# Kernel optimization log

Hardware: AMD Instinct MI355X
Metric: run time of the kernel (lower is better)

The kernel has to match this reference:

```python
"""Hybrid diffusion / flow-matching backbone layer over latent tokens (parallel head groups).

Inputs:
  x     (BATCH, SEQ, D_MODEL)      noisy latent tokens, flattened grid t -> (t // GRID_W, t % GRID_W)
  c     (BATCH, D_MODEL)           per-sample conditioning (timestep + pooled condition)
  ctx   (BATCH, CTX_LEN, D_MODEL)  context tokens (un-noised prefix of the same trunk)
  c_ctx (D_MODEL,)                 learned constant conditioning vector for context tokens
  plus per-layer parameters stacked over a leading DEPTH axis.
Output:
  (BATCH, SEQ, D_MODEL) latent stream after DEPTH layers.

Each layer: adaLN-modulated sandwich-normed token-mixing sub-layer whose mixing width is split into
(a) bidirectional multi-scale retention heads (chunkwise recurrent form, one scan per direction,
    latent scans start from the context's final state of that direction) and
(b) FNet-style Fourier channel groups (real part of the 2-D DFT over positions x group channels),
concatenated into one output projection; then an adaLN-modulated sandwich-normed gated ConvFFN.
"""
import jax, jax.numpy as jnp
from jax import lax

D_MODEL = 1024
BATCH = 16
SEQ = 4096
DEPTH = 1

CTX_LEN = 256
GRID_W = 64
RET_W = D_MODEL // 2
RET_HEADS = 4
RET_HEAD_DIM = RET_W // RET_HEADS
FOURIER_W = D_MODEL - RET_W
FOURIER_GROUPS = 4
FOURIER_GROUP_DIM = FOURIER_W // FOURIER_GROUPS
MIX_W = RET_W + FOURIER_W
IN_W = 4 * RET_W + FOURIER_W
D_FF = ((8 * D_MODEL // 3 + 127) // 128) * 128
CONV_WIDTH = 3
CHUNK = 128
ROPE_BASE = 10000.0
NORM_EPS = 1e-6
N_MOD = 6


def rms_norm(x, g):
    xf = x.astype(jnp.float32)
    xf = xf * lax.rsqrt(jnp.mean(xf * xf, axis=-1, keepdims=True) + NORM_EPS)
    return xf.astype(x.dtype) * g


def modulate(h, shift, scale):
    return h * (1 + scale) + shift


def adaln(cond, w, b):
    return jnp.split(jax.nn.silu(cond) @ w + b, N_MOD, axis=-1)


def split_heads(t):
    bsz, length, _ = t.shape
    return t.reshape(bsz, length, RET_HEADS, RET_HEAD_DIM).transpose(0, 2, 1, 3).astype(jnp.float32)


def axial_rope(length):
    t = jnp.arange(length)
    row = (t // GRID_W).astype(jnp.float32)
    col = (t % GRID_W).astype(jnp.float32)
    n_freq = RET_HEAD_DIM // 4
    freqs = ROPE_BASE ** (-jnp.arange(n_freq, dtype=jnp.float32) / n_freq)
    ang = jnp.concatenate([row[:, None] * freqs, col[:, None] * freqs], axis=-1)
    return jnp.cos(ang), jnp.sin(ang)


def apply_rope(t, cos, sin):
    half = RET_HEAD_DIM // 2
    t1, t2 = t[..., :half], t[..., half:]
    return jnp.concatenate([t1 * cos - t2 * sin, t1 * sin + t2 * cos], axis=-1)


def retention_scan(q, k, v, log_gamma, init_state, strict):
    """Chunkwise-recurrent retention in one direction.
    q, k (B,H,L,dk), v (B,H,L,dv) float32; log_gamma (H,); init_state (B,H,dk,dv) is the state
    decayed to the position just before the first token. strict=True excludes the diagonal."""
    bsz, heads, length, dk = q.shape
    dv = v.shape[-1]
    n_chunks = length // CHUNK
    pos = jnp.arange(CHUNK, dtype=jnp.float32)
    diff = pos[:, None] - pos[None, :]
    mask = diff > 0 if strict else diff >= 0
    dmask = jnp.where(mask[None], jnp.exp(jnp.where(mask, diff, 0.0)[None] * log_gamma[:, None, None]), 0.0)
    qc = q.reshape(bsz, heads, n_chunks, CHUNK, dk)
    kc = k.reshape(bsz, heads, n_chunks, CHUNK, dk)
    vc = v.reshape(bsz, heads, n_chunks, CHUNK, dv)
    scores = jnp.einsum('bhncd,bhnmd->bhncm', qc, kc) * dmask[:, None]
    intra = jnp.einsum('bhncm,bhnme->bhnce', scores, vc)
    zeta = jnp.exp((CHUNK - 1 - pos)[None, :] * log_gamma[:, None])
    xi = jnp.exp((pos + 1)[None, :] * log_gamma[:, None])
    kv = jnp.einsum('bhnmd,bhnme->nbhde', kc * zeta[None, :, None, :, None], vc)
    chunk_decay = jnp.exp(CHUNK * log_gamma)[None, :, None, None]

    def step(state, kv_i):
        return state * chunk_decay + kv_i, state

    _, prev = lax.scan(step, init_state, kv)
    cross = jnp.einsum('bhncd,nbhde->bhnce', qc * xi[None, :, None, :, None], prev)
    return (intra + cross).reshape(bsz, heads, length, dv)


def context_states(h_ctx, w_in, lg_f, lg_b):
    """Final retention states of the context sequence for both directions (context tokens only)."""
    kv = h_ctx @ w_in[:, RET_W:3 * RET_W]
    k, v = jnp.split(kv, 2, axis=-1)
    k = split_heads(k) * RET_HEAD_DIM ** -0.5
    v = split_heads(v)
    length = k.shape[2]
    m = jnp.arange(length, dtype=jnp.float32)
    w_f = jnp.exp((length - 1 - m)[None, :] * lg_f[:, None])
    w_b = jnp.exp(m[None, :] * lg_b[:, None])
    s_f = jnp.einsum('bhld,hl,bhle->bhde', k, w_f, v)
    s_b = jnp.einsum('bhld,hl,bhle->bhde', k, w_b, v)
    return s_f, s_b


def fourier_mix(f):
    bsz, length, _ = f.shape
    fg = f.reshape(bsz, length, FOURIER_GROUPS, FOURIER_GROUP_DIM).astype(jnp.float32)
    out = jnp.fft.fft2(fg, axes=(1, 3), norm="ortho").real
    return out.reshape(bsz, length, FOURIER_W).astype(f.dtype)


def token_mixer(h, w_in, w_out, lg_f, lg_b, init_f, init_b, rope):
    proj = h @ w_in
    q, k, v, g, f = jnp.split(proj, [RET_W, 2 * RET_W, 3 * RET_W, 4 * RET_W], axis=-1)
    q = split_heads(q)
    k = split_heads(k) * RET_HEAD_DIM ** -0.5
    v = split_heads(v)
    if rope is not None:
        q = apply_rope(q, *rope)
        k = apply_rope(k, *rope)
    o_f = retention_scan(q, k, v, lg_f, init_f, strict=False)
    flip = lambda t: jnp.flip(t, axis=2)
    o_b = flip(retention_scan(flip(q), flip(k), flip(v), lg_b, init_b, strict=True))
    o = o_f + o_b
    o = o * lax.rsqrt(jnp.mean(o * o, axis=-1, keepdims=True) + NORM_EPS)
    bsz, length = h.shape[0], h.shape[1]
    o = o.transpose(0, 2, 1, 3).reshape(bsz, length, RET_W).astype(h.dtype)
    ret = o * jax.nn.silu(g)
    return jnp.concatenate([ret, fourier_mix(f)], axis=-1) @ w_out


def conv_ffn(h, w_up, conv_w, conv_b, w_down, rows):
    bsz, length, _ = h.shape
    u = (h @ w_up).reshape(bsz, rows, length // rows, 2 * D_FF)
    up = jnp.pad(u, ((0, 0), (0, 0), (1, 1), (0, 0)))
    u = up[:, :, :-2] * conv_w[0] + up[:, :, 1:-1] * conv_w[1] + up[:, :, 2:] * conv_w[2] + conv_b
    a, b = jnp.split(u.reshape(bsz, length, 2 * D_FF), 2, axis=-1)
    return (jax.nn.silu(a) * b) @ w_down


def setup_inputs(seed: int = 0) -> dict:
    key = jax.random.key(seed)
    ks = jax.random.split(key, 20)
    nrm = lambda k, shape, s: jax.random.normal(k, shape, jnp.float32) * s
    base = 1.0 - 2.0 ** (-5.0 - jnp.arange(RET_HEADS, dtype=jnp.float32))
    logit = jnp.log(base / (1.0 - base))
    return {
        "x": nrm(ks[0], (BATCH, SEQ, D_MODEL), 1.0),
        "c": nrm(ks[1], (BATCH, D_MODEL), 1.0),
        "ctx": nrm(ks[2], (BATCH, CTX_LEN, D_MODEL), 1.0),
        "c_ctx": nrm(ks[3], (D_MODEL,), 1.0),
        "w_ada": nrm(ks[4], (DEPTH, D_MODEL, N_MOD * D_MODEL), D_MODEL ** -0.5),
        "b_ada": nrm(ks[5], (DEPTH, N_MOD * D_MODEL), 0.02),
        "g_mix_pre": 1.0 + nrm(ks[6], (DEPTH, D_MODEL), 0.05),
        "g_mix_post": 1.0 + nrm(ks[7], (DEPTH, D_MODEL), 0.05),
        "g_ffn_pre": 1.0 + nrm(ks[8], (DEPTH, D_MODEL), 0.05),
        "g_ffn_post": 1.0 + nrm(ks[9], (DEPTH, D_MODEL), 0.05),
        "w_in": nrm(ks[10], (DEPTH, D_MODEL, IN_W), D_MODEL ** -0.5),
        "ret_decay_fwd": logit[None] + nrm(ks[11], (DEPTH, RET_HEADS), 0.1),
        "ret_decay_bwd": logit[None] + nrm(ks[12], (DEPTH, RET_HEADS), 0.1),
        "w_out": nrm(ks[13], (DEPTH, MIX_W, D_MODEL), MIX_W ** -0.5),
        "w_up": nrm(ks[14], (DEPTH, D_MODEL, 2 * D_FF), D_MODEL ** -0.5),
        "conv_w": nrm(ks[15], (DEPTH, CONV_WIDTH, 2 * D_FF), CONV_WIDTH ** -0.5),
        "conv_b": nrm(ks[16], (DEPTH, 2 * D_FF), 0.02),
        "w_down": nrm(ks[17], (DEPTH, D_FF, D_MODEL), D_FF ** -0.5),
    }


def reference(x, c, ctx, c_ctx, w_ada, b_ada, g_mix_pre, g_mix_post, g_ffn_pre, g_ffn_post,
              w_in, ret_decay_fwd, ret_decay_bwd, w_out, w_up, conv_w, conv_b, w_down):
    seq_len = x.shape[1]
    rows = seq_len // GRID_W
    rope = axial_rope(seq_len)
    ctx_s = ctx
    for layer in range(DEPTH):
        lg_f = jax.nn.log_sigmoid(ret_decay_fwd[layer].astype(jnp.float32))
        lg_b = jax.nn.log_sigmoid(ret_decay_bwd[layer].astype(jnp.float32))
        sh_a, sc_a, gt_a, sh_f, sc_f, gt_f = [m[:, None, :] for m in adaln(c, w_ada[layer], b_ada[layer])]
        csh_a, csc_a, cgt_a, csh_f, csc_f, cgt_f = adaln(c_ctx, w_ada[layer], b_ada[layer])
        h_ctx = modulate(rms_norm(ctx_s, g_mix_pre[layer]), csh_a, csc_a)
        s_f, s_b = context_states(h_ctx, w_in[layer], lg_f, lg_b)
        h_lat = modulate(rms_norm(x, g_mix_pre[layer]), sh_a, sc_a)
        mix = token_mixer(h_lat, w_in[layer], w_out[layer], lg_f, lg_b, s_f, s_b, rope)
        x = x + gt_a * rms_norm(mix, g_mix_post[layer])
        h_ffn = modulate(rms_norm(x, g_ffn_pre[layer]), sh_f, sc_f)
        ffn = conv_ffn(h_ffn, w_up[layer], conv_w[layer], conv_b[layer], w_down[layer], rows)
        x = x + gt_f * rms_norm(ffn, g_ffn_post[layer])
        if layer + 1 < DEPTH:
            zero = jnp.zeros_like(s_f)
            mix_c = token_mixer(h_ctx, w_in[layer], w_out[layer], lg_f, lg_b, zero, zero, None)
            ctx_s = ctx_s + cgt_a * rms_norm(mix_c, g_mix_post[layer])
            h_cffn = modulate(rms_norm(ctx_s, g_ffn_pre[layer]), csh_f, csc_f)
            ffn_c = conv_ffn(h_cffn, w_up[layer], conv_w[layer], conv_b[layer], w_down[layer], 1)
            ctx_s = ctx_s + cgt_f * rms_norm(ffn_c, g_ffn_post[layer])
    return x
```

## Files before the change

kernel.hip:

```cpp
#include <hip/hip_runtime.h>
#include <cstdio>
#include <cstdint>
namespace pg8 {
#define PG8_LAS __attribute__((address_space(3)))
typedef unsigned short bf16_t;
typedef short bf16x8 __attribute__((ext_vector_type(8)));
typedef float f32x4 __attribute__((ext_vector_type(4)));
typedef unsigned u32x4 __attribute__((ext_vector_type(4)));
constexpr int BM = 256, BK = 64, HALF = 128, HTB = HALF * BK * 2  , STAGE_BYTES = 8 * HTB, NXCD = 8, WGM = 8;

__host__ __device__ __forceinline__ int lds_byte(int r, int c) { const int st = (r >> 4) * 2 + (c >> 5), rr = r & 15, cc = c & 31, ob = rr * 64 + cc * 2; return st * 1024 + (ob ^ (((ob >> 9) & 1) << 5)); }
__host__ __device__ __forceinline__ void stage_rc(int b, int& R, int& C) { const int st = b / 1024, sb = b % 1024, swz = sb ^ (((sb >> 9) & 1) << 5); R = (st >> 1) * 16 + swz / 64; C = (st & 1) * 32 + (swz % 64) / 2; }
__host__ __device__ __forceinline__ int perm32(int rho) { const int n = rho >> 4, i = rho & 15; return 8 * (i >> 2) + 4 * n + (i & 3); }

struct Unit { int pm, pn; };
struct Gemm { const bf16_t* A; const bf16_t* Bt; int M, N, K; };

struct StaticOrder {
    int nM, nN, nwg, G, c, wgm;
    __host__ __device__ void init(int M, int N, int G_, int c_, int wgm_ = 4) { nM = M / BM; nN = N / BM; nwg = nM * nN; G = G_; c = c_; wgm = wgm_; }
    __host__ __device__ bool next(int i, Unit& u) const {
        const long L = (long)i * G + c; if (L >= nwg) return false;
        int wgid = (int)L; { const int q = nwg / NXCD, r = nwg % NXCD, xcd = wgid % NXCD, off = wgid / NXCD; wgid = (xcd < r ? xcd * (q + 1) : r * (q + 1) + (xcd - r) * q) + off; }
        const int nig = wgm * nN, gid = wgid / nig, fm = gid * wgm, gsz = (nM - fm) < wgm ? (nM - fm) : wgm;
        u.pm = fm + ((wgid % nig) % gsz); u.pn = (wgid % nig) / gsz; return true;
    }
    __device__ __forceinline__ void a_ready(const Unit&) const {}
    __device__ __forceinline__ void done(const Unit&) const {}
};

__device__ __forceinline__ unsigned cvt_pk_bf16(float lo, float hi) { unsigned r; asm volatile("v_cvt_pk_bf16_f32 %0, %1, %2" : "=v"(r) : "v"(lo), "v"(hi)); return r; }
struct EpiF32 {
    static constexpr bool PERM = false, AFTER_DRAIN = false, PERMA = false, HAS_PREFETCH = false;
    float* C; int ldc;
    __device__ __forceinline__ void operator()(const f32x4 (&acc)[2][2][4][2], const Unit& u, int wr, int wc, int fr, int fq) const {
        const int row0 = u.pm * BM + wr * 64 + fr, col0 = u.pn * BM + wc * 32 + 4 * fq;
#pragma unroll
        for (int ai = 0; ai < 2; ++ai)
#pragma unroll
            for (int m = 0; m < 4; ++m) { float* rowp = C + (size_t)(row0 + ai * HALF + m * 16) * ldc + col0;
#pragma unroll
                for (int bj = 0; bj < 2; ++bj)
#pragma unroll
                    for (int n = 0; n < 2; ++n) *(f32x4*)(rowp + bj * HALF + n * 16) = acc[ai][bj][m][n]; }
    }
};
struct EpiBf16 {
    static constexpr bool PERM = true, AFTER_DRAIN = false, PERMA = false, HAS_PREFETCH = false;
    bf16_t* O; int ldc;
    __device__ __forceinline__ void operator()(const f32x4 (&acc)[2][2][4][2], const Unit& u, int wr, int wc, int fr, int fq) const {
        const int row0 = u.pm * BM + wr * 64 + fr; const int col0 = u.pn * BM + wc * 32 + 8 * fq;
#pragma unroll
        for (int ai = 0; ai < 2; ++ai)
#pragma unroll
            for (int m = 0; m < 4; ++m) { bf16_t* rowp = O + (size_t)(row0 + ai * HALF + m * 16) * ldc + col0;
#pragma unroll
                for (int bj = 0; bj < 2; ++bj) { const f32x4 v0 = acc[ai][bj][m][0], v1 = acc[ai][bj][m][1];
                    u32x4 w; w.x = cvt_pk_bf16(v0[0], v0[1]); w.y = cvt_pk_bf16(v0[2], v0[3]); w.z = cvt_pk_bf16(v1[0], v1[1]); w.w = cvt_pk_bf16(v1[2], v1[3]);
                    *(u32x4*)(rowp + bj * HALF) = w; } }
    }
};

struct EpiInProj {
    static constexpr bool PERM = true, AFTER_DRAIN = false, PERMA = false, HAS_PREFETCH = false;
    bf16_t* O; int mode;
    __device__ __forceinline__ void store8(bf16_t* p, f32x4 v0, f32x4 v1) const {
        u32x4 w; w.x = cvt_pk_bf16(v0[0], v0[1]); w.y = cvt_pk_bf16(v0[2], v0[3]); w.z = cvt_pk_bf16(v1[0], v1[1]); w.w = cvt_pk_bf16(v1[2], v1[3]); *(u32x4*)p = w; }
    __device__ __forceinline__ void operator()(const f32x4 (&acc)[2][2][4][2], const Unit& u, int wr, int wc, int fr, int fq) const {
        const float KS = 0.08838834764831845f;
        constexpr size_t NHc = 4, SEQc = 4096, DHc = 128, LCc = 256, QKVG_T = (size_t)16 * NHc * SEQc * DHc;
        size_t base, bjstep; int pitch;
        if (mode == 0) {
            if (u.pn < 8) { base = (size_t)(u.pn >> 1) * QKVG_T + (((size_t)(u.pm >> 4) * NHc + 2 * (u.pn & 1)) * SEQc + (size_t)(u.pm & 15) * BM) * DHc; bjstep = SEQc * DHc; pitch = (int)DHc; }
            else { base = 4 * QKVG_T + (((((size_t)(u.pm >> 4) * 4 + 2 * (u.pn - 8)) * 8 + 2 * wc + (fq >> 1)) * SEQc + (size_t)(u.pm & 15) * BM) * 16 + 8 * (fq & 1)) - (size_t)(wc * 32 + 8 * fq);
                   bjstep = (size_t)8 * SEQc * 16; pitch = 16; }
        } else { base = (size_t)(u.pn >> 1) * (16 * NHc * LCc * DHc) + (((size_t)u.pm * NHc + 2 * (u.pn & 1)) * LCc) * DHc; bjstep = LCc * DHc; pitch = (int)DHc; }
        bf16_t* Ob = O + base + wc * 32 + 8 * fq;
        const int rl0 = wr * 64 + fr;
        if (mode == 0 && u.pn < 4) {
            int fqo = fq; asm volatile("" : "+v"(fqo));
            f32x4 rv;
#pragma unroll
            for (int j = 0; j < 4; ++j) rv[j] = exp2f(-(float)(16 * (wc & 1) + 4 * fqo + j) * (13.287712379549449f / 32.f)) * 0.15915494309189535f;
            const float ks = (u.pn >= 2) ? KS : 1.f;
            if (wc < 2) {
#pragma unroll
                for (int ai = 0; ai < 2; ++ai) { const float pos = (float)((4 * u.pm + 2 * ai + wr) & 63); f32x4 cs, sn;
#pragma unroll
                    for (int j = 0; j < 4; ++j) { const float a = pos * rv[j]; cs[j] = __builtin_amdgcn_cosf(a) * ks; sn[j] = __builtin_amdgcn_sinf(a) * ks; }
#pragma unroll
                    for (int m = 0; m < 4; ++m) { bf16_t* rowp = Ob + (size_t)(rl0 + ai * HALF + m * 16) * pitch;
#pragma unroll
                        for (int bj = 0; bj < 2; ++bj) { const f32x4 t1 = acc[ai][bj][m][0], t2 = acc[ai][bj][m][1]; store8(rowp + bj * bjstep, t1 * cs - t2 * sn, t1 * sn + t2 * cs); } }
                    asm volatile("" ::: "memory"); }
            } else {
#pragma unroll
                for (int m = 0; m < 4; ++m) { const float pos = (float)(16 * m + fr); f32x4 cs, sn;
#pragma unroll
                    for (int j = 0; j < 4; ++j) { const float a = pos * rv[j]; cs[j] = __builtin_amdgcn_cosf(a) * ks; sn[j] = __builtin_amdgcn_sinf(a) * ks; }
#pragma unroll
                    for (int ai = 0; ai < 2; ++ai) { bf16_t* rowp = Ob + (size_t)(rl0 + ai * HALF + m * 16) * pitch;
#pragma unroll
                        for (int bj = 0; bj < 2; ++bj) { const f32x4 t1 = acc[ai][bj][m][0], t2 = acc[ai][bj][m][1]; store8(rowp + bj * bjstep, t1 * cs - t2 * sn, t1 * sn + t2 * cs); } }
                    asm volatile("" ::: "memory"); }
            }
        } else {
            const float sc = (mode == 1 && u.pn < 2) ? KS : 1.f;
#pragma unroll
            for (int ai = 0; ai < 2; ++ai)
#pragma unroll
                for (int m = 0; m < 4; ++m) { bf16_t* rowp = Ob + (size_t)(rl0 + ai * HALF + m * 16) * pitch;
#pragma unroll
                    for (int bj = 0; bj < 2; ++bj) store8(rowp + bj * bjstep, acc[ai][bj][m][0] * sc, acc[ai][bj][m][1] * sc); }
        }
    }
};
__device__ __forceinline__ f32x4 dpp_shr1(f32x4 v) { f32x4 r;
#pragma unroll
    for (int j = 0; j < 4; ++j) { const float x = v[j]; r[j] = __int_as_float(__builtin_amdgcn_update_dpp(0, __float_as_int(x), 0x111, 0xf, 0xf, true)); }
    return r; }
__device__ __forceinline__ f32x4 dpp_shl1(f32x4 v) { f32x4 r;
#pragma unroll
    for (int j = 0; j < 4; ++j) { const float x = v[j]; r[j] = __int_as_float(__builtin_amdgcn_update_dpp(0, __float_as_int(x), 0x101, 0xf, 0xf, true)); }
    return r; }
struct EpiUp {
    static constexpr bool PERM = true, AFTER_DRAIN = false, PERMA = true, HAS_PREFETCH = true;
    bf16_t* O; const float* cw; const float* cb;
    typedef float f32x2 __attribute__((ext_vector_type(2)));
    typedef unsigned u32x2 __attribute__((ext_vector_type(2)));
    static constexpr int CONV_LDS = STAGE_BYTES;
    __device__ __forceinline__ void prefetch(PG8_LAS unsigned char* lds, const Unit& u, int wid, int lane, int ui) const {
        if (wid < 4) { const int q = wid * 64 + lane, vec = q >> 5, part = q & 31; constexpr int NUPc = 5632, DFFc = 2816;
            const float* src = ((vec & 3) == 3 ? cb : cw + (vec & 3) * NUPc) + (vec >> 2) * DFFc + u.pn * HALF + part * 4;
            __builtin_amdgcn_global_load_lds((const unsigned*)src, (PG8_LAS unsigned*)(lds + CONV_LDS + (ui & 1) * 4096 + wid * 1024), 16, 0, 0); }
    }
    static __device__ __forceinline__ f32x2 fma2(f32x2 a, f32x2 b, f32x2 c) { return __builtin_elementwise_fma(a, b, c); }
    __device__ __forceinline__ void run(const f32x4 (&acc)[2][2][4][2], const Unit& u, int wr, int wc, int fr, int fq, PG8_LAS unsigned char* lds, int ui) const {
        constexpr int DFFc = 2816;
        const float SA = -1.4426950408889634f, SB = -0.6931471805599453f;
        u32x2 keep[2][4];
#pragma unroll
        for (int n = 0; n < 2; ++n) {
            const PG8_LAS f32x4* cv = (const PG8_LAS f32x4*)(lds + CONV_LDS + (ui & 1) * 4096 + (wc * 32 + 8 * fq + 4 * n) * 4);
            const f32x4 wa0 = cv[0] * SA, wa1 = cv[32] * SA, wa2 = cv[64] * SA, ba = cv[96] * SA;
            const f32x4 wb0 = cv[128] * SB, wb1 = cv[160] * SB, wb2 = cv[192] * SB, bb = cv[224] * SB;
#pragma unroll
            for (int ai = 0; ai < 2; ++ai) {
                bf16_t* rowp = O + (size_t)(u.pm * BM + ai * HALF + wr * 64 + 4 * fr) * DFFc + (u.pn * HALF + wc * 32 + 8 * fq);
                const f32x4 pa = dpp_shr1(acc[ai][0][3][n]), pb = dpp_shr1(acc[ai][1][3][n]), na = dpp_shl1(acc[ai][0][0][n]), nb = dpp_shl1(acc[ai][1][0][n]);
#pragma unroll
                for (int m = 0; m < 4; ++m) {
                    const f32x4 ap = (m == 0) ? pa : acc[ai][0][m == 0 ? 0 : m - 1][n], bp = (m == 0) ? pb : acc[ai][1][m == 0 ? 0 : m - 1][n];
                    const f32x4 an = (m == 3) ? na : acc[ai][0][m == 3 ? 3 : m + 1][n], bn = (m == 3) ? nb : acc[ai][1][m == 3 ? 3 : m + 1][n];
                    const f32x4 ac = acc[ai][0][m][n], bc = acc[ai][1][m][n];
                    f32x2 alo = fma2(wa1.lo, ac.lo, ba.lo), ahi = fma2(wa1.hi, ac.hi, ba.hi), blo = fma2(wb1.lo, bc.lo, bb.lo), bhi = fma2(wb1.hi, bc.hi, bb.hi);
                    alo = fma2(wa0.lo, ap.lo, alo); ahi = fma2(wa0.hi, ap.hi, ahi); blo = fma2(wb0.lo, bp.lo, blo); bhi = fma2(wb0.hi, bp.hi, bhi);
                    alo = fma2(wa2.lo, an.lo, alo); ahi = fma2(wa2.hi, an.hi, ahi); blo = fma2(wb2.lo, bn.lo, blo); bhi = fma2(wb2.hi, bn.hi, bhi);
                    f32x2 elo, ehi; elo.x = __builtin_amdgcn_exp2f(alo.x); elo.y = __builtin_amdgcn_exp2f(alo.y); ehi.x = __builtin_amdgcn_exp2f(ahi.x); ehi.y = __builtin_amdgcn_exp2f(ahi.y);
                    elo = elo + 1.f; ehi = ehi + 1.f;
                    f32x2 rlo, rhi; rlo.x = __builtin_amdgcn_rcpf(elo.x); rlo.y = __builtin_amdgcn_rcpf(elo.y); rhi.x = __builtin_amdgcn_rcpf(ehi.x); rhi.y = __builtin_amdgcn_rcpf(ehi.y);
                    const f32x2 olo = (alo * blo) * rlo, ohi = (ahi * bhi) * rhi;
                    u32x2 w; w.x = cvt_pk_bf16(olo.x, olo.y); w.y = cvt_pk_bf16(ohi.x, ohi.y);
                    if (n == 0) keep[ai][m] = w;
                    else { u32x4 w4; w4.x = keep[ai][m].x; w4.y = keep[ai][m].y; w4.z = w.x; w4.w = w.y; *(u32x4*)(rowp + (size_t)m * DFFc) = w4; }
                }
                asm volatile("" ::: "memory");
            }
        }
    }
};
template <class Epi, class Sched, bool ALIGN_EPI = false, bool SP2 = false>
__device__ __forceinline__ void gemm_phase(PG8_LAS unsigned char* lds, const Gemm g, const Sched& S, const Epi& E) {
    int tid_o = threadIdx.x; asm volatile("" : "+v"(tid_o));
    const int tid = tid_o, wid = __builtin_amdgcn_readfirstlane(tid >> 6), lane = tid & 63, wr = wid >> 2, wc = wid & 3, fr = lane & 15, fq = lane >> 4;
    const int K = g.K, nt = K / BK;
    unsigned voffA[2], voffB[2];
#pragma unroll
    for (int i = 0; i < 2; ++i) { int R, C; stage_rc(tid * 16 + i * 8192, R, C); const int Rb = Epi::PERM ? ((R & ~31) + perm32(R & 31)) : R;
        const int Ra = Epi::PERMA ? ((R & ~63) | ((R & 15) << 2) | ((R >> 4) & 3)) : R;
        voffA[i] = (unsigned)(Ra * K + C) * 2u; voffB[i] = (unsigned)(Rb * K + C) * 2u; }
    const size_t kstep = (size_t)(BK * 2);
    const size_t hstep = (size_t)HALF * K * 2;
    const size_t tstep = 2 * hstep;
    const unsigned ldsw = (unsigned)wid * 1024u;
    const int aoff = lds_byte(wr * 64 + fr, fq * 8), boff = lds_byte(wc * 32 + fr, fq * 8);
#define PG8_SA(b, h) (((b) * 2 + (h)) * HTB)
#define PG8_SB(b, h) ((4 + (b) * 2 + (h)) * HTB)
#define PG8_STAGE(bufoff, gbase, voff) do { _Pragma("unroll") for (int _i = 0; _i < 2; ++_i) \
        __builtin_amdgcn_global_load_lds((const unsigned*)((const char*)(gbase) + (voff)[_i]), (PG8_LAS unsigned*)(lds + (bufoff) + ldsw + _i * 8192), 16, 0, 0); } while (0)
#define PG8_LDA(dst, b, h) do { _Pragma("unroll") for (int m = 0; m < 4; ++m) _Pragma("unroll") for (int k = 0; k < 2; ++k) dst[m][k] = *(const PG8_LAS bf16x8*)(lds + PG8_SA(b, h) + aoff + m * 2048 + k * 1024); } while (0)
#define PG8_LDB(dst, b, h) do { _Pragma("unroll") for (int n = 0; n < 2; ++n) _Pragma("unroll") for (int k = 0; k < 2; ++k) dst[n][k] = *(const PG8_LAS bf16x8*)(lds + PG8_SB(b, h) + boff + n * 2048 + k * 1024); } while (0)
#define PG8_MMA(ai, bj, At, Bt) do { __builtin_amdgcn_s_setprio(1); _Pragma("unroll") for (int m = 0; m < 4; ++m) _Pragma("unroll") for (int n = 0; n < 2; ++n) _Pragma("unroll") for (int k = 0; k < 2; ++k) \
        acc[ai][bj][m][n] = __builtin_amdgcn_mfma_f32_16x16x32_bf16(Bt[n][k], At[m][k], acc[ai][bj][m][n], 0, 0, 0); __builtin_amdgcn_s_setprio(0); } while (0)
#define PG8_WAIT_V(n) asm volatile("s_waitcnt vmcnt(" #n ")" ::: "memory")
#define PG8_WAIT_L(n) asm volatile("s_waitcnt lgkmcnt(" #n ")" ::: "memory")
#define PG8_BAR __builtin_amdgcn_s_barrier()
#define PG8_SCHED __builtin_amdgcn_sched_barrier(0)
    Unit cur, nxt; int ui = 0;
    if (!S.next(0, cur)) return;
    f32x4 acc[2][2][4][2];
#pragma unroll
    for (int a = 0; a < 2; ++a)
#pragma unroll
        for (int b = 0; b < 2; ++b)
#pragma unroll
            for (int m = 0; m < 4; ++m)
#pragma unroll
                for (int n = 0; n < 2; ++n) acc[a][b][m][n] = (f32x4){0.f, 0.f, 0.f, 0.f};
    bf16x8 At[4][2], B0[2][2], B1[2][2];
    const char* cA = (const char*)g.A + (size_t)cur.pm * tstep; const char* cB = (const char*)g.Bt + (size_t)cur.pn * tstep;
    S.a_ready(cur);
    if constexpr (Epi::HAS_PREFETCH) E.prefetch(lds, cur, wid, lane, ui);
    if constexpr (SP2) {
        PG8_STAGE(PG8_SB(0, 0), cB, voffB); PG8_STAGE(PG8_SB(0, 1), cB + hstep, voffB); PG8_STAGE(PG8_SA(0, 0), cA, voffA); PG8_STAGE(PG8_SA(0, 1), cA + hstep, voffA);
        if (wr == 1) PG8_BAR;
        PG8_WAIT_V(2); PG8_BAR;
        PG8_STAGE(PG8_SB(1, 0), cB + kstep, voffB); PG8_STAGE(PG8_SA(1, 0), cA + kstep, voffA); PG8_STAGE(PG8_SB(1, 1), cB + hstep + kstep, voffB);
        PG8_WAIT_V(6); PG8_BAR;
    } else {
        PG8_STAGE(PG8_SB(0, 0), cB, voffB); PG8_STAGE(PG8_SA(0, 0), cA, voffA); PG8_STAGE(PG8_SB(0, 1), cB + hstep, voffB); PG8_STAGE(PG8_SA(0, 1), cA + hstep, voffA);
        if (wr == 1) PG8_BAR;
        PG8_WAIT_V(4); PG8_BAR;
        PG8_STAGE(PG8_SB(1, 0), cB + kstep, voffB); PG8_STAGE(PG8_SA(1, 0), cA + kstep, voffA); PG8_STAGE(PG8_SB(1, 1), cB + hstep + kstep, voffB);
        PG8_WAIT_V(6); PG8_BAR;
    }
    for (;;) {
        const bool has_next = S.next(ui + 1, nxt);
        const char* nA = has_next ? (const char*)g.A + (size_t)nxt.pm * tstep : cA; const char* nB = has_next ? (const char*)g.Bt + (size_t)nxt.pn * tstep : cB;
        for (int t = 0; t < nt; t += 2) {
            const bool last = (t == nt - 2);
            const char* a1 = cA + (size_t)(t + 1) * kstep;
            const char* a2 = last ? nA : cA + (size_t)(t + 2) * kstep; const char* b2 = last ? nB : cB + (size_t)(t + 2) * kstep;
            const char* a3 = a2 + kstep; const char* b3 = b2 + kstep;
            if (last && has_next) S.a_ready(nxt);
            if constexpr (SP2) {
            PG8_LDB(B0, 0, 0); PG8_LDB(B1, 0, 1); PG8_SCHED; PG8_LDA(At, 0, 0); PG8_STAGE(PG8_SA(1, 1), a1 + hstep, voffA);
            PG8_WAIT_V(8); PG8_WAIT_L(0); PG8_BAR; PG8_MMA(0, 0, At, B0); PG8_MMA(0, 1, At, B1); PG8_BAR; PG8_SCHED;
            PG8_LDA(At, 0, 1); PG8_STAGE(PG8_SB(0, 0), b2, voffB); PG8_STAGE(PG8_SB(0, 1), b2 + hstep, voffB); PG8_STAGE(PG8_SA(0, 0), a2, voffA);
            PG8_WAIT_V(8); PG8_WAIT_L(0); PG8_BAR; PG8_MMA(1, 0, At, B0); PG8_MMA(1, 1, At, B1); PG8_BAR; PG8_SCHED;
            PG8_LDB(B0, 1, 0); PG8_LDB(B1, 1, 1); PG8_SCHED; PG8_LDA(At, 1, 0); PG8_STAGE(PG8_SA(0, 1), a2 + hstep, voffA);
            PG8_WAIT_V(8); PG8_WAIT_L(0); PG8_BAR; PG8_MMA(0, 0, At, B0); PG8_MMA(0, 1, At, B1); PG8_BAR; PG8_SCHED;
            PG8_LDA(At, 1, 1); PG8_STAGE(PG8_SB(1, 0), b3, voffB); PG8_STAGE(PG8_SB(1, 1), b3 + hstep, voffB); PG8_STAGE(PG8_SA(1, 0), a3, voffA);
            PG8_WAIT_V(8); PG8_WAIT_L(0); PG8_BAR; PG8_MMA(1, 0, At, B0); PG8_MMA(1, 1, At, B1); PG8_BAR; PG8_SCHED;
            } else {
            PG8_LDB(B0, 0, 0); PG8_SCHED; PG8_LDA(At, 0, 0); PG8_STAGE(PG8_SA(1, 1), a1 + hstep, voffA);
            PG8_WAIT_L(8); PG8_BAR; PG8_WAIT_L(0); PG8_MMA(0, 0, At, B0); PG8_BAR; PG8_SCHED;
            PG8_LDB(B1, 0, 1); PG8_STAGE(PG8_SB(0, 0), b2, voffB);
            PG8_BAR; PG8_WAIT_L(0); PG8_MMA(0, 1, At, B1); PG8_BAR;
            PG8_LDA(At, 0, 1); PG8_STAGE(PG8_SA(0, 0), a2, voffA);
            PG8_BAR; PG8_WAIT_L(0); PG8_MMA(1, 0, At, B0); PG8_BAR; PG8_SCHED;
            PG8_STAGE(PG8_SB(0, 1), b2 + hstep, voffB);
            PG8_WAIT_V(6); PG8_BAR; PG8_MMA(1, 1, At, B1); PG8_BAR;
            PG8_LDB(B0, 1, 0); PG8_SCHED; PG8_LDA(At, 1, 0); PG8_STAGE(PG8_SA(0, 1), a2 + hstep, voffA);
            PG8_WAIT_L(8); PG8_BAR; PG8_WAIT_L(0); PG8_MMA(0, 0, At, B0); PG8_BAR; PG8_SCHED;
            PG8_LDB(B1, 1, 1); PG8_STAGE(PG8_SB(1, 0), b3, voffB);
            PG8_BAR; PG8_WAIT_L(0); PG8_MMA(0, 1, At, B1); PG8_BAR;
            PG8_LDA(At, 1, 1); PG8_STAGE(PG8_SA(1, 0), a3, voffA);
            PG8_BAR; PG8_WAIT_L(0); PG8_MMA(1, 0, At, B0); PG8_BAR; PG8_SCHED;
            PG8_STAGE(PG8_SB(1, 1), b3 + hstep, voffB);
            PG8_WAIT_V(6); PG8_BAR; PG8_MMA(1, 1, At, B1); PG8_BAR;
            }
        }
        if constexpr (ALIGN_EPI) { if (wr == 0) PG8_BAR; }
        if constexpr (Epi::HAS_PREFETCH) { E.run(acc, cur, wr, wc, fr, fq, lds, ui); S.done(cur); }
        else if constexpr (!Epi::AFTER_DRAIN) { E(acc, cur, wr, wc, fr, fq); S.done(cur); }
        if (!has_next) break;
#pragma unroll
        for (int a = 0; a < 2; ++a)
#pragma unroll
            for (int b = 0; b < 2; ++b)
#pragma unroll
                for (int m = 0; m < 4; ++m)
#pragma unroll
                    for (int n = 0; n < 2; ++n) acc[a][b][m][n] = (f32x4){0.f, 0.f, 0.f, 0.f};
        cur = nxt; cA = nA; cB = nB; ++ui;
        if constexpr (Epi::HAS_PREFETCH) E.prefetch(lds, cur, wid, lane, ui);
        if constexpr (ALIGN_EPI) { if (wr == 1) PG8_BAR; }
    }
    PG8_WAIT_V(0);
    if constexpr (!ALIGN_EPI) { if (wr == 0) PG8_BAR; }
    PG8_BAR;
    if constexpr (Epi::AFTER_DRAIN) { E.fused(acc, cur, wr, wc, fr, fq, lds, wid, lane); S.done(cur); }
#undef PG8_SA
#undef PG8_SB
#undef PG8_STAGE
#undef PG8_LDA
#undef PG8_LDB
#undef PG8_MMA
#undef PG8_WAIT_V
#undef PG8_WAIT_L
#undef PG8_BAR
#undef PG8_SCHED
}
}

#include <hip/hip_cooperative_groups.h>
namespace cg = cooperative_groups;
#ifndef MK_ONE_LAUNCH
#define MK_ONE_LAUNCH 1
#endif
#ifndef WGM_G1
#define WGM_G1 4
#endif
#ifndef WGM_G2
#define WGM_G2 4
#endif
#ifndef WGM_G3
#define WGM_G3 4
#endif
#ifndef WGM_G4
#define WGM_G4 4
#endif
constexpr int NWAVES = 8, NTHR = 512;
constexpr int NB = 16, SEQ = 4096, D = 1024, M = NB * SEQ, LCTX = 256, MCTX = NB * LCTX, NH = 4, DH = 128, RETW = 512, INW = 2560, DFF = 2816, NUP = 5632, NMOD = 6144;
constexpr float NORM_EPS = 1e-6f;
constexpr size_t MiB = 1u << 20;
constexpr size_t WS_CTL = 0, CTL_ZERO_BYTES = 1 * MiB;
constexpr size_t WS_TG2 = 256 * 1024;
constexpr size_t WS_TM = 384 * 1024;
constexpr size_t WS_MODP = 1 * MiB;
constexpr size_t WS_WIN = 5 * MiB, WS_WOUT = 10 * MiB, WS_WUP = 12 * MiB, WS_WDN = 23 * MiB;
constexpr size_t WS_SCTX = 29 * MiB;
constexpr size_t WS_HCTX = 38 * MiB, WS_CKV = 46 * MiB;
constexpr size_t WS_H = 64 * MiB;
constexpr size_t WS_PROJ = 192 * MiB;
constexpr size_t WS_MIXOUT = 192 * MiB;
constexpr size_t WS_ACT = 544 * MiB;
constexpr size_t WS_FFN = 320 * MiB;
constexpr size_t WS_X1B = 896 * MiB;
constexpr size_t QKVG_T = (size_t)NB * NH * SEQ * DH;
constexpr size_t PROJ_Y = 4 * QKVG_T;
constexpr size_t CKV_T = (size_t)NB * NH * LCTX * DH;
constexpr size_t WS_END = 1024 * MiB;
constexpr int LDS_BYTES = 147456;

#define LAS __attribute__((address_space(3)))
typedef unsigned short bf16;
typedef unsigned v4u __attribute__((ext_vector_type(4)));
typedef unsigned v2u __attribute__((ext_vector_type(2)));
typedef float f32x4 __attribute__((ext_vector_type(4)));
__device__ __forceinline__ unsigned f2bf(float f) { unsigned u = __builtin_bit_cast(unsigned, f); return (u + 0x7fffu + ((u >> 16) & 1u)) >> 16; }
__device__ __forceinline__ unsigned pk2(float lo, float hi) { unsigned r; asm("v_cvt_pk_bf16_f32 %0, %1, %2" : "=v"(r) : "v"(lo), "v"(hi)); return r; }
__device__ __forceinline__ float bf2f(unsigned short b) { return __builtin_bit_cast(float, ((unsigned)b) << 16); }
__device__ __forceinline__ float bflo(unsigned w) { return __builtin_bit_cast(float, w << 16); }
__device__ __forceinline__ float bfhi(unsigned w) { return __builtin_bit_cast(float, w & 0xffff0000u); }
__device__ __forceinline__ float silu_f(float x) { return x / (1.f + __expf(-x)); }
__device__ __forceinline__ float wave_sum(float v) {
#pragma unroll
    for (int o = 1; o < 64; o <<= 1) v += __shfl_xor(v, o);
    return v;
}

struct Args { const float* in[18]; float* out; unsigned char* ws; int ph_lo, ph_hi; };
struct Frame {
    unsigned char* lds; int tid, lane, wave, vcu, G;
    const float *x, *c, *ctx, *c_ctx, *w_ada, *b_ada, *g_mix_pre, *g_mix_post, *g_ffn_pre, *g_ffn_post, *w_in, *dec_f, *dec_b, *w_out, *w_up, *conv_w, *conv_b, *w_down;
    float* out; unsigned char* ws;
};

template <int MODE>
__device__ __forceinline__ void p0_transpose_item(const float* W, int K, int N, int nblk, bf16* WT, float* scr, int item, int lane) {
    const int kb = item / nblk, nb = item % nblk, k0 = 64 * kb, n0 = 32 * nb;
    int sc = n0 + (lane & 31);
    if (MODE == 1 && sc < 1024) { const int lc = sc & 127; sc = (sc & ~127) + 64 * ((lc >> 2) & 1) + 16 * (lc >> 5) + 4 * ((lc >> 3) & 3) + (lc & 3); }
    if (MODE == 2) { const int tcn = sc & 255; sc = (tcn >> 7) * 2816 + 128 * (sc >> 8) + (tcn & 127); }
    float wl[32];
#pragma unroll
    for (int i = 0; i < 32; ++i) { const int kk = 2 * i + (lane >> 5); int kr = k0 + kk;
        if (MODE == 3 && kr >= 512 && (kr & 127) > 64) kr = (kr & ~127) + 192 - (kr & 127);
        wl[i] = W[(size_t)kr * N + sc]; }
#pragma unroll
    for (int i = 0; i < 32; ++i) { const int kk = 2 * i + (lane >> 5); scr[kk * 33 + (lane & 31)] = wl[i]; }
    asm volatile("s_waitcnt lgkmcnt(0)" ::: "memory");
    const int c = lane & 7;
#pragma unroll
    for (int j = 0; j < 4; ++j) { const int n = (lane >> 3) + 8 * j; const float* s = scr + (8 * c) * 33 + n;
        v4u o; o.x = pk2(s[0 * 33], s[1 * 33]); o.y = pk2(s[2 * 33], s[3 * 33]); o.z = pk2(s[4 * 33], s[5 * 33]); o.w = pk2(s[6 * 33], s[7 * 33]);
        *(v4u*)(WT + (size_t)(n0 + n) * K + k0 + 8 * c) = o; }
    asm volatile("s_waitcnt lgkmcnt(0)" ::: "memory");
}

__device__ __forceinline__ void ph_prep_w(Frame& F) {
    __syncthreads();
    float* scr = (float*)(F.lds + F.wave * 16384);
    const int gw = F.vcu * NWAVES + F.wave, NGW = F.G * NWAVES;
    constexpr int I_IN = (D / 64) * (2048 / 32), I_OUT = (D / 64) * (D / 32), I_UP = (D / 64) * (NUP / 32), I_DN = (DFF / 64) * (D / 32);
    for (int it = gw; it < I_IN; it += NGW) p0_transpose_item<1>(F.w_in, D, INW, 64, (bf16*)(F.ws + WS_WIN), scr, it, F.lane);
    __syncthreads();
    {
        float* Wl = (float*)F.lds; float* tc = Wl + 16 * 128; float* ts = tc + 128;
        if (F.tid < 128) { tc[F.tid] = __builtin_amdgcn_cosf((float)F.tid * (1.f / 128.f)); ts[F.tid] = __builtin_amdgcn_sinf((float)F.tid * (1.f / 128.f)); }
        bf16* WT = (bf16*)(F.ws + WS_WIN);
        const float fsc = 0.0013810679320049757f;
        for (int it = blockIdx.x; it < 64 * 4; it += F.G) {
            const int kb = it >> 2, g = it & 3;
            __syncthreads();
            { float wq[4];
#pragma unroll
              for (int q = 0; q < 4; ++q) { const int i = F.tid + NTHR * q; wq[q] = F.w_in[(size_t)(kb * 16 + (i >> 7)) * INW + 2048 + g * 128 + (i & 127)]; }
#pragma unroll
              for (int q = 0; q < 4; ++q) Wl[F.tid + NTHR * q] = wq[q]; }
            __syncthreads();
            const int o = F.tid & 127, kq = F.tid >> 7, p = o >> 1, part = o & 1;
            float a0 = 0.f, a1 = 0.f, a2 = 0.f, a3 = 0.f;
            for (int c = 0; c < 128; ++c) {
                const int ix = (c * p) & 127;
                float cf = part ? -ts[ix] : tc[ix];
                if (p == 0 && part) cf = tc[(64 * c) & 127];
                a0 += Wl[(4 * kq + 0) * 128 + c] * cf; a1 += Wl[(4 * kq + 1) * 128 + c] * cf; a2 += Wl[(4 * kq + 2) * 128 + c] * cf; a3 += Wl[(4 * kq + 3) * 128 + c] * cf;
            }
            v2u w; w.x = pk2(a0 * fsc, a1 * fsc); w.y = pk2(a2 * fsc, a3 * fsc);
            *(v2u*)(WT + (size_t)(2048 + g * 128 + o) * D + kb * 16 + 4 * kq) = w;
        }
    }
    __syncthreads();
}
__device__ __forceinline__ void ph_prep_wrest(Frame& F, int gw, int NGW) {
    __syncthreads();
    float* scr = (float*)(F.lds + F.wave * 16384);
    constexpr int I_OUT = (D / 64) * (D / 32), I_UP = (D / 64) * (NUP / 32), I_DN = (DFF / 64) * (D / 32);
    for (int it = gw; it < I_OUT + I_UP + I_DN; it += NGW) {
        int r = it;
        if (r < I_OUT) { p0_transpose_item<3>(F.w_out, D, D, D / 32, (bf16*)(F.ws + WS_WOUT), scr, r, F.lane); continue; } r -= I_OUT;
        if (r < I_UP) { p0_transpose_item<2>(F.w_up, D, NUP, NUP / 32, (bf16*)(F.ws + WS_WUP), scr, r, F.lane); continue; } r -= I_UP;
        p0_transpose_item<0>(F.w_down, DFF, D, D / 32, (bf16*)(F.ws + WS_WDN), scr, r, F.lane);
    }
    __syncthreads();
}
__device__ __forceinline__ void ph_prep_ada(Frame& F) {
    __syncthreads();
    float* sil = (float*)F.lds;
    float* red = (float*)(F.lds + 16384);
    float* modp = (float*)(F.ws + WS_MODP);
    for (int it = blockIdx.x; it < 24 * 8; it += F.G) {
        const int jc = it % 24, kc = it / 24;
        const int col = jc * 256 + (F.tid & 255), kh = F.tid >> 8;
        float wv[64];
#pragma unroll
        for (int j = 0; j < 64; ++j) wv[j] = F.w_ada[(size_t)(kc * 128 + kh * 64 + j) * NMOD + col];
        { float cv[5];
#pragma unroll
          for (int q = 0; q < 5; ++q) { const int i = F.tid + NTHR * q, r = i >> 7, kk = i & 127; cv[q] = (i < 17 * 128) ? ((r < 16) ? F.c[r * D + kc * 128 + kk] : F.c_ctx[kc * 128 + kk]) : 0.f; }
#pragma unroll
          for (int q = 0; q < 5; ++q) { const int i = F.tid + NTHR * q; if (i < 17 * 128) sil[i] = silu_f(cv[q]); } }
        __syncthreads();
        float acc[17];
#pragma unroll
        for (int r = 0; r < 17; ++r) acc[r] = 0.f;
#pragma unroll
        for (int j = 0; j < 64; ++j) { const float w = wv[j];
#pragma unroll
            for (int r = 0; r < 17; ++r) acc[r] += sil[r * 128 + kh * 64 + j] * w; }
        if (kh == 1) {
#pragma unroll
            for (int r = 0; r < 17; ++r) red[r * 256 + (F.tid & 255)] = acc[r]; }
        __syncthreads();
        if (kh == 0) {
#pragma unroll
            for (int r = 0; r < 17; ++r) modp[(size_t)(kc * 17 + r) * NMOD + col] = acc[r] + red[r * 256 + (F.tid & 255)]; }
        __syncthreads();
    }
}
__device__ __forceinline__ float mod_val(const Frame& F, int mr, int ch, int col) {
    const float* modp = (const float*)(F.ws + WS_MODP); const int j = ch * D + col; float s = F.b_ada[j];
#pragma unroll
    for (int kc = 0; kc < 8; ++kc) s += modp[(size_t)(kc * 17 + mr) * NMOD + j];
    return s;
}
__device__ __forceinline__ void ph_norm1(Frame& F) {
    float* vA = (float*)F.lds; float* vB = vA + D; float* vAc = vB + D; float* vBc = vAc + D;
    for (int grp = blockIdx.x; grp < M / 256; grp += F.G) {
        const int mr = grp / 16;
        __syncthreads();
        for (int col = F.tid; col < D; col += NTHR) { const float gp = F.g_mix_pre[col];
            vA[col] = gp * (1.f + mod_val(F, mr, 1, col)); vB[col] = mod_val(F, mr, 0, col);
            vAc[col] = gp * (1.f + mod_val(F, 16, 1, col)); vBc[col] = mod_val(F, 16, 0, col); }
        __syncthreads();
        for (int r = 2 * F.wave; r < 256 + 16; r += 2 * NWAVES) {
            const bool is_ctx = r >= 256;
            const float* src = is_ctx ? F.ctx + ((size_t)grp * 16 + (r - 256)) * D : F.x + ((size_t)grp * 256 + r) * D;
            bf16* dst = is_ctx ? (bf16*)(F.ws + WS_HCTX) + ((size_t)grp * 16 + (r - 256)) * D : (bf16*)(F.ws + WS_H) + ((size_t)grp * 256 + r) * D;
            const float* pa = is_ctx ? vAc : vA; const float* pb = is_ctx ? vBc : vB;
            f32x4 v[2][4]; float ss[2];
#pragma unroll
            for (int q = 0; q < 2; ++q) { const f32x4* xr = (const f32x4*)(src + (size_t)q * D) + F.lane;
#pragma unroll
                for (int j = 0; j < 4; ++j) v[q][j] = xr[64 * j]; }
#pragma unroll
            for (int q = 0; q < 2; ++q) { ss[q] = 0.f;
#pragma unroll
                for (int j = 0; j < 4; ++j) ss[q] += (v[q][j].x * v[q][j].x + v[q][j].y * v[q][j].y) + (v[q][j].z * v[q][j].z + v[q][j].w * v[q][j].w); }
#pragma unroll
            for (int q = 0; q < 2; ++q) { const float rstd = rsqrtf(wave_sum(ss[q]) * (1.f / D) + NORM_EPS);
                unsigned long long* o8 = (unsigned long long*)(dst + (size_t)q * D) + F.lane;
#pragma unroll
                for (int j = 0; j < 4; ++j) { const int c0 = 4 * F.lane + 256 * j; const f32x4 a = *(const f32x4*)(pa + c0), b = *(const f32x4*)(pb + c0);
                    const f32x4 h = v[q][j] * rstd * a + b;
                    o8[64 * j] = (unsigned long long)pk2(h.x, h.y) | ((unsigned long long)pk2(h.z, h.w) << 32); } }
        }
    }
}
__device__ __forceinline__ float log_gamma(const float* dec, int h) { const float xv = dec[h]; return -log1pf(expf(-xv)); }
constexpr size_t WS_ST = 512 * MiB;
typedef short s16x4 __attribute__((ext_vector_type(4)));
typedef short bf16x8 __attribute__((ext_vector_type(8)));
#define RET_KP 272
#define RET_VP 144
__device__ __forceinline__ bf16x8 tr2(LAS unsigned char* a0, LAS unsigned char* a1) {
    const s16x4 lo = __builtin_amdgcn_ds_read_tr16_b64_v4i16((LAS s16x4*)a0), hi = __builtin_amdgcn_ds_read_tr16_b64_v4i16((LAS s16x4*)a1);
    return __builtin_shufflevector(lo, hi, 0, 1, 2, 3, 4, 5, 6, 7);
}
__device__ __forceinline__ v4u scale8(v4u w, float z) {
    v4u o;
#pragma unroll
    for (int j = 0; j < 4; ++j) o[j] = pk2(bflo(w[j]) * z, bfhi(w[j]) * z);
    return o;
}
__device__ __forceinline__ int r1_sw(int row) { return ((row & 3) << 1) | (((row >> 3) & 1) << 3); }
__device__ __forceinline__ void ph_ret_states(Frame& F, LAS unsigned char* L, int ch) {
    const bf16* proj = (const bf16*)(F.ws + WS_PROJ); const bf16* ckv = (const bf16*)(F.ws + WS_CKV); bf16* ST = (bf16*)(F.ws + WS_ST);
    const int w = F.wave, l = F.lane, fq = l >> 4, g = l >> 4, q = (l & 15) >> 2, p = l & 3, wd = w >> 2, we = w & 3;
    constexpr int TILEB = 128 * 256, BUFB = 2 * TILEB;
    {
        const int dir = ch & 1, h = (ch >> 1) & 3, b = ch >> 3;
        const float l2 = log_gamma(dir ? F.dec_b : F.dec_f, h) * 1.4426950408889634f;
        const float cd = exp2f(128.f * l2);
        float zv[4]; int woff[4];
#pragma unroll
        for (int i = 0; i < 4; ++i) { const int qi = F.tid + 512 * i, c = qi >> 4; zv[i] = exp2f((float)(dir ? c : 127 - c) * l2); woff[i] = c * 256 + (((qi & 15) ^ r1_sw(c)) << 4); }
        const int trow = 8 * g + q, tsw = r1_sw(trow);
        int aoff[4], boff[2];
#pragma unroll
        for (int mf = 0; mf < 4; ++mf) aoff[mf] = trow * 256 + ((((8 * wd + 2 * mf) + (p >> 1)) ^ tsw) << 4) + (p & 1) * 8;
#pragma unroll
        for (int nf = 0; nf < 2; ++nf) boff[nf] = trow * 256 + ((((4 * we + 2 * nf) + (p >> 1)) ^ tsw) << 4) + (p & 1) * 8;
        pg8::f32x4 acc[4][2];
#pragma unroll
        for (int mf = 0; mf < 4; ++mf)
#pragma unroll
            for (int nf = 0; nf < 2; ++nf) acc[mf][nf] = (pg8::f32x4){0.f, 0.f, 0.f, 0.f};
        v4u kA[4], vA[4], kB[4], vB[4];
        __syncthreads();
#define R1_SRC(s, kp, vp) do { if ((s) < 2) { const int cchunk = dir ? 1 - (s) : (s); kp = ckv + ((size_t)(b * NH + h) * LCTX + cchunk * 128) * DH; vp = kp + CKV_T; } \
            else { const int n_ = dir ? 31 - ((s) - 2) : (s) - 2; kp = proj + QKVG_T + ((size_t)(b * NH + h) * SEQ + n_ * 128) * DH; vp = kp + QKVG_T; } } while (0)
#define R1_ISSUE(s, kr, vr) do { const bf16* kp_; const bf16* vp_; R1_SRC(s, kp_, vp_); \
            _Pragma("unroll") for (int i = 0; i < 4; ++i) { const int qi = F.tid + 512 * i; kr[i] = *(const v4u*)(kp_ + qi * 8); vr[i] = *(const v4u*)(vp_ + qi * 8); } } while (0)
#define R1_WRITE(s, buf, kr, vr) do { LAS unsigned char* kb_ = L + (buf) * BUFB; LAS unsigned char* vb_ = kb_ + TILEB; \
            _Pragma("unroll") for (int i = 0; i < 4; ++i) { *(LAS v4u*)(kb_ + woff[i]) = kr[i]; *(LAS v4u*)(vb_ + woff[i]) = scale8(vr[i], zv[i]); } } while (0)
#define R1_STEP(s, buf, ST_) do { \
            if (ST_) { const int n = dir ? 31 - ((s) - 2) : (s) - 2; \
                bf16* sp = ST + ((size_t)(((b * NH + h) * 2 + dir) * 32 + n) << 14) + (size_t)(32 * we + (l & 15)) * DH + 64 * wd + 4 * fq; \
                _Pragma("unroll") for (int mf = 0; mf < 4; ++mf) _Pragma("unroll") for (int nf = 0; nf < 2; ++nf) { v2u o; o.x = pk2(acc[mf][nf][0], acc[mf][nf][1]); o.y = pk2(acc[mf][nf][2], acc[mf][nf][3]); *(v2u*)(sp + nf * 16 * DH + mf * 16) = o; } } \
            _Pragma("unroll") for (int mf = 0; mf < 4; ++mf) _Pragma("unroll") for (int nf = 0; nf < 2; ++nf) acc[mf][nf] = acc[mf][nf] * cd; \
            LAS unsigned char* kb = L + (buf) * BUFB; LAS unsigned char* vb = kb + TILEB; \
            _Pragma("unroll") for (int ks = 0; ks < 4; ++ks) { bf16x8 Bv[2]; \
                _Pragma("unroll") for (int nf = 0; nf < 2; ++nf) { LAS unsigned char* va = vb + boff[nf] + ks * 32 * 256; Bv[nf] = tr2(va, va + 4 * 256); } \
                _Pragma("unroll") for (int mf = 0; mf < 4; ++mf) { LAS unsigned char* ka = kb + aoff[mf] + ks * 32 * 256; const bf16x8 A = tr2(ka, ka + 4 * 256); \
                    _Pragma("unroll") for (int nf = 0; nf < 2; ++nf) acc[mf][nf] = __builtin_amdgcn_mfma_f32_16x16x32_bf16(A, Bv[nf], acc[mf][nf], 0, 0, 0); } } } while (0)
        R1_ISSUE(0, kA, vA); R1_WRITE(0, 0, kA, vA);
        __syncthreads();
        R1_ISSUE(1, kA, vA); R1_ISSUE(2, kB, vB);
        R1_STEP(0, 0, false); R1_WRITE(1, 1, kA, vA); __syncthreads(); R1_ISSUE(3, kA, vA);
        R1_STEP(1, 1, false); R1_WRITE(2, 0, kB, vB); __syncthreads(); R1_ISSUE(4, kB, vB);
#pragma unroll 1
        for (int s = 2; s < 34; s += 2) {
            const int s3 = (s + 3 < 34) ? s + 3 : 33, s4 = (s + 4 < 34) ? s + 4 : 33;
            R1_STEP(s, 0, true);
            R1_WRITE(s + 1, 1, kA, vA);
            __syncthreads();
            R1_ISSUE(s3, kA, vA);
            R1_STEP(s + 1, 1, true);
            R1_WRITE(s + 2, 0, kB, vB);
            __syncthreads();
            R1_ISSUE(s4, kB, vB);
        }
#undef R1_SRC
#undef R1_ISSUE
#undef R1_WRITE
#undef R1_STEP
    }
}
__device__ __forceinline__ void ph_ret_states_rs(Frame& F, LAS unsigned char* L, int ch) {
    const bf16* proj = (const bf16*)(F.ws + WS_PROJ); const bf16* ckv = (const bf16*)(F.ws + WS_CKV); bf16* ST = (bf16*)(F.ws + WS_ST);
    const int w = F.wave, l = F.lane;
    constexpr int TILEB = 128 * 256, BUFB = 2 * TILEB;
    const int dir = ch & 1, h = (ch >> 1) & 3, b = ch >> 3;
    const float l2 = log_gamma(dir ? F.dec_b : F.dec_f, h) * 1.4426950408889634f;
    __syncthreads();
#define RS_SRC(s, kp, vp) do { if ((s) < 2) { const int cchunk = dir ? 1 - (s) : (s); kp = ckv + ((size_t)(b * NH + h) * LCTX + cchunk * 128) * DH; vp = kp + CKV_T; } \
        else { const int n_ = dir ? 31 - ((s) - 2) : (s) - 2; kp = proj + QKVG_T + ((size_t)(b * NH + h) * SEQ + n_ * 128) * DH; vp = kp + QKVG_T; } } while (0)
    if (w < 4) {
        const int lt = F.tid;
        float zv[8]; int woff[8];
#pragma unroll
        for (int i = 0; i < 8; ++i) { const int qi = lt + 256 * i, c = qi >> 4; zv[i] = exp2f((float)(dir ? c : 127 - c) * l2); woff[i] = c * 256 + (((qi & 15) ^ r1_sw(c)) << 4); }
        v4u kA[8], vA[8], kB[8], vB[8];
#define RS_ISSUE(s, kr, vr) do { const bf16* kp_; const bf16* vp_; RS_SRC(s, kp_, vp_); \
            _Pragma("unroll") for (int i = 0; i < 8; ++i) { const int qi = lt + 256 * i; kr[i] = *(const v4u*)(kp_ + qi * 8); vr[i] = *(const v4u*)(vp_ + qi * 8); } } while (0)
#define RS_WRITE(buf, kr, vr) do { LAS unsigned char* kb_ = L + (buf) * BUFB; LAS unsigned char* vb_ = kb_ + TILEB; \
            _Pragma("unroll") for (int i = 0; i < 8; ++i) { *(LAS v4u*)(kb_ + woff[i]) = kr[i]; *(LAS v4u*)(vb_ + woff[i]) = scale8(vr[i], zv[i]); } } while (0)
        RS_ISSUE(0, kA, vA); RS_WRITE(0, kA, vA);
        __syncthreads();
        RS_ISSUE(1, kA, vA); RS_ISSUE(2, kB, vB);
#pragma unroll 1
        for (int s = 0; s < 34; s += 2) {
            const int s3 = (s + 3 < 34) ? s + 3 : 33, s4 = (s + 4 < 34) ? s + 4 : 33;
            RS_WRITE(1, kA, vA); __syncthreads(); RS_ISSUE(s3, kA, vA);
            RS_WRITE(0, kB, vB); __syncthreads(); RS_ISSUE(s4, kB, vB);
        }
#undef RS_ISSUE
#undef RS_WRITE
    } else {
        const int cw = w - 4, wd = cw >> 1, we = cw & 1, fq = l >> 4, g = l >> 4, q = (l & 15) >> 2, p = l & 3;
        const float cd = exp2f(128.f * l2);
        const int trow = 8 * g + q, tsw = r1_sw(trow);
        int aoff[4], boff[4];
#pragma unroll
        for (int mf = 0; mf < 4; ++mf) { aoff[mf] = trow * 256 + ((((8 * wd + 2 * mf) + (p >> 1)) ^ tsw) << 4) + (p & 1) * 8; boff[mf] = trow * 256 + ((((8 * we + 2 * mf) + (p >> 1)) ^ tsw) << 4) + (p & 1) * 8; }
        pg8::f32x4 acc[4][4];
#pragma unroll
        for (int mf = 0; mf < 4; ++mf)
#pragma unroll
            for (int nf = 0; nf < 4; ++nf) acc[mf][nf] = (pg8::f32x4){0.f, 0.f, 0.f, 0.f};
#define RS_STEP(s, buf, ST_) do { \
            if (ST_) { const int n = dir ? 31 - ((s) - 2) : (s) - 2; \
                bf16* sp = ST + ((size_t)(((b * NH + h) * 2 + dir) * 32 + n) << 14) + (size_t)(64 * we + (l & 15)) * DH + 64 * wd + 4 * fq; \
                _Pragma("unroll") for (int mf = 0; mf < 4; ++mf) _Pragma("unroll") for (int nf = 0; nf < 4; ++nf) { v2u o; o.x = pk2(acc[mf][nf][0], acc[mf][nf][1]); o.y = pk2(acc[mf][nf][2], acc[mf][nf][3]); *(v2u*)(sp + nf * 16 * DH + mf * 16) = o; } } \
            _Pragma("unroll") for (int mf = 0; mf < 4; ++mf) _Pragma("unroll") for (int nf = 0; nf < 4; ++nf) acc[mf][nf] = acc[mf][nf] * cd; \
            LAS unsigned char* kb = L + (buf) * BUFB; LAS unsigned char* vb = kb + TILEB; \
            _Pragma("unroll") for (int ks = 0; ks < 4; ++ks) { bf16x8 Bv[4]; \
                _Pragma("unroll") for (int nf = 0; nf < 4; ++nf) { LAS unsigned char* va = vb + boff[nf] + ks * 32 * 256; Bv[nf] = tr2(va, va + 4 * 256); } \
                _Pragma("unroll") for (int mf = 0; mf < 4; ++mf) { LAS unsigned char* ka = kb + aoff[mf] + ks * 32 * 256; const bf16x8 A = tr2(ka, ka + 4 * 256); \
                    _Pragma("unroll") for (int nf = 0; nf < 4; ++nf) acc[mf][nf] = __builtin_amdgcn_mfma_f32_16x16x32_bf16(A, Bv[nf], acc[mf][nf], 0, 0, 0); } } } while (0)
        __syncthreads();
        RS_STEP(0, 0, false); __syncthreads();
        RS_STEP(1, 1, false); __syncthreads();
#pragma unroll 1
        for (int s = 2; s < 34; s += 2) {
            RS_STEP(s, 0, true); __syncthreads();
            RS_STEP(s + 1, 1, true); __syncthreads();
        }
#undef RS_STEP
    }
#undef RS_SRC
}
__device__ __forceinline__ void ph_ret_out(Frame& F, LAS unsigned char* L) {
    const __amdgpu_buffer_rsrc_t rp = __builtin_amdgcn_make_buffer_rsrc((void*)(F.ws + WS_PROJ), (short)0, (int)((size_t)M * INW * 2), 0x00020000);
    const __amdgpu_buffer_rsrc_t rs = __builtin_amdgcn_make_buffer_rsrc((void*)(F.ws + WS_ST), (short)0, (int)((size_t)NB * NH * 2 * 32 * 16384 * 2), 0x00020000);
    const __amdgpu_buffer_rsrc_t rm = __builtin_amdgcn_make_buffer_rsrc((void*)(F.ws + WS_H), (short)0, (int)((size_t)M * D * 2), 0x00020000);
    const int w = F.wave, l = F.lane, fq = l >> 4, g = l >> 4, q = (l & 15) >> 2, p = l & 3, li = l & 15;
    constexpr int TB = 128 * RET_KP;
    LAS unsigned char* Kt = L; LAS unsigned char* Vt = L + TB; LAS unsigned char* Tf = L + 2 * TB; LAS unsigned char* Tb = L + 3 * TB;
    const int iloc = 16 * w + li;
    v4u r0[4], r1[4];
    int vkv[4], vst[4];
#pragma unroll
    for (int i = 0; i < 4; ++i) { const int qi = F.tid + 512 * i; vkv[i] = qi * 16; vst[i] = qi * 16; }
    const int vq = (iloc * DH + 8 * fq) * 2, vg = (iloc * DH + 4 * fq) * 2, vo = (iloc * D + 4 * fq) * 2;
#define R2_ISSUE_KV(it) do { const int n_ = (it) & 31, h_ = ((it) >> 5) & 3, b_ = (it) >> 7; const int s0_ = (((b_ * NH + h_) * SEQ + n_ * 128) * DH) * 2; \
        _Pragma("unroll") for (int i = 0; i < 4; ++i) { r0[i] = __builtin_amdgcn_raw_buffer_load_b128(rp, vkv[i], s0_ + (int)(QKVG_T * 2), 0); r1[i] = __builtin_amdgcn_raw_buffer_load_b128(rp, vkv[i], s0_ + (int)(2 * QKVG_T * 2), 0); } } while (0)
#define R2_ISSUE_Q(it, dst) do { const int n_ = (it) & 31, h_ = ((it) >> 5) & 3, b_ = (it) >> 7; const int s0_ = (((b_ * NH + h_) * SEQ + n_ * 128) * DH) * 2; \
        _Pragma("unroll") for (int ks = 0; ks < 4; ++ks) dst[ks] = __builtin_amdgcn_raw_buffer_load_b128(rp, vq + ks * 64, s0_, 0); } while (0)
    v4u Qn[4];
    if ((int)blockIdx.x < NB * NH * 32) { R2_ISSUE_KV((int)blockIdx.x); R2_ISSUE_Q((int)blockIdx.x, Qn); }
    for (int item = blockIdx.x; item < NB * NH * 32; item += F.G) {
        const int n = item & 31, h = (item >> 5) & 3, b = item >> 7;
        const size_t tok0 = (size_t)b * SEQ + n * 128;
        int ilo = iloc; asm volatile("" : "+v"(ilo));
        const float l2f = log_gamma(F.dec_f, h) * 1.4426950408889634f, l2b = log_gamma(F.dec_b, h) * 1.4426950408889634f;
        bf16x8 Qf[4];
#pragma unroll
        for (int ks = 0; ks < 4; ++ks) Qf[ks] = __builtin_bit_cast(bf16x8, Qn[ks]);
#pragma unroll
        for (int i = 0; i < 4; ++i) { const int qi = F.tid + 512 * i, off = (qi >> 4) * RET_KP + (qi & 15) * 16; *(LAS v4u*)(Kt + off) = r0[i]; *(LAS v4u*)(Vt + off) = r1[i]; }
        __syncthreads();
        v4u r2[4], r3[4];
        { const int sf = ((((b * NH + h) * 2 + 0) * 32 + n) << 15), sb = ((((b * NH + h) * 2 + 1) * 32 + n) << 15);
#pragma unroll
          for (int i = 0; i < 4; ++i) { r2[i] = __builtin_amdgcn_raw_buffer_load_b128(rs, vst[i], sf, 0); r3[i] = __builtin_amdgcn_raw_buffer_load_b128(rs, vst[i], sb, 0); } }
        bf16x8 Pk[4];
#pragma unroll
        for (int hv = 0; hv < 2; ++hv) {
            pg8::f32x4 st[4];
#pragma unroll
            for (int m4 = 0; m4 < 4; ++m4) { const int mf = 4 * hv + m4; st[m4] = (pg8::f32x4){0.f, 0.f, 0.f, 0.f};
#pragma unroll
                for (int ks = 0; ks < 4; ++ks) { const bf16x8 A = *(const LAS bf16x8*)(Kt + (16 * mf + li) * RET_KP + (32 * ks + 8 * fq) * 2);
                    st[m4] = __builtin_amdgcn_mfma_f32_16x16x32_bf16(A, Qf[ks], st[m4], 0, 0, 0); } }
#pragma unroll
            for (int s2 = 0; s2 < 2; ++s2) { const int s = 2 * hv + s2; float v[8];
#pragma unroll
                for (int hh = 0; hh < 2; ++hh)
#pragma unroll
                    for (int r = 0; r < 4; ++r) { const int j = 32 * s + 16 * hh + 4 * fq + r; const int dd = ilo - j;
                        const float dm = exp2f(dd >= 0 ? (float)dd * l2f : (float)(-dd) * l2b); v[4 * hh + r] = st[2 * s2 + hh][r] * dm; }
                v4u pkd; pkd.x = pk2(v[0], v[1]); pkd.y = pk2(v[2], v[3]); pkd.z = pk2(v[4], v[5]); pkd.w = pk2(v[6], v[7]);
                Pk[s] = __builtin_bit_cast(bf16x8, pkd); }
            asm volatile("" ::: "memory");
        }
        pg8::f32x4 ot[8];
#pragma unroll
        for (int mf = 0; mf < 8; ++mf) { pg8::f32x4 o = (pg8::f32x4){0.f, 0.f, 0.f, 0.f};
#pragma unroll
            for (int s = 0; s < 4; ++s) { LAS unsigned char* va = Vt + (32 * s + 4 * g + q) * RET_KP + (16 * mf + 4 * p) * 2;
                const bf16x8 A = tr2(va, va + 16 * RET_KP);
                o = __builtin_amdgcn_mfma_f32_16x16x32_bf16(A, Pk[s], o, 0, 0, 0); }
            ot[mf] = o; }
#pragma unroll
        for (int i = 0; i < 4; ++i) { const int qi = F.tid + 512 * i, off = (qi >> 4) * RET_KP + (qi & 15) * 16; *(LAS v4u*)(Tf + off) = r2[i]; *(LAS v4u*)(Tb + off) = r3[i]; }
        __syncthreads();
        if (item + F.G < NB * NH * 32) { R2_ISSUE_KV(item + F.G); R2_ISSUE_Q(item + F.G, Qn); }
        const float xf = exp2f((float)(iloc + 1) * l2f), xb = exp2f((float)(128 - iloc) * l2b);
        const int sg = (((b * NH + h) * SEQ + n * 128) * DH) * 2 + (int)(3 * QKVG_T * 2), so = (int)((tok0 * D + h * DH) * 2);
        v2u gw[8];
#pragma unroll
        for (int mf = 0; mf < 8; ++mf) gw[mf] = __builtin_amdgcn_raw_buffer_load_b64(rp, vg + 32 * mf, sg, 0);
        float ss = 0.f;
#pragma unroll
        for (int mf = 0; mf < 8; ++mf) {
            pg8::f32x4 c1 = (pg8::f32x4){0.f, 0.f, 0.f, 0.f}, c2 = c1;
#pragma unroll
            for (int ks = 0; ks < 4; ++ks) { const bf16x8 Af = *(const LAS bf16x8*)(Tf + (16 * mf + li) * RET_KP + (32 * ks + 8 * fq) * 2);
                const bf16x8 Ab = *(const LAS bf16x8*)(Tb + (16 * mf + li) * RET_KP + (32 * ks + 8 * fq) * 2);
                c1 = __builtin_amdgcn_mfma_f32_16x16x32_bf16(Af, Qf[ks], c1, 0, 0, 0);
                c2 = __builtin_amdgcn_mfma_f32_16x16x32_bf16(Ab, Qf[ks], c2, 0, 0, 0); }
            const pg8::f32x4 o = ot[mf] + c1 * xf + c2 * xb; ot[mf] = o; ss += (o[0] * o[0] + o[1] * o[1]) + (o[2] * o[2] + o[3] * o[3]);
        }
        ss += __shfl_xor(ss, 16); ss += __shfl_xor(ss, 32);
        const float rstd = rsqrtf(ss * (1.f / DH) + NORM_EPS);
#pragma unroll
        for (int mf = 0; mf < 8; ++mf) { const v2u gv = gw[mf];
            v2u o; o.x = pk2(ot[mf][0] * rstd * silu_f(bflo(gv.x)), ot[mf][1] * rstd * silu_f(bfhi(gv.x))); o.y = pk2(ot[mf][2] * rstd * silu_f(bflo(gv.y)), ot[mf][3] * rstd * silu_f(bfhi(gv.y)));
            __builtin_amdgcn_raw_buffer_store_b64(o, rm, vo + 32 * mf, so, 0); }
    }
#undef R2_ISSUE_KV
#undef R2_ISSUE_Q
}
typedef float cf2 __attribute__((ext_vector_type(2)));
__device__ __forceinline__ cf2 cmul(cf2 a, cf2 b) { return cf2{a.x * b.x - a.y * b.y, a.x * b.y + a.y * b.x}; }
template <int CTRL> __device__ __forceinline__ float qperm(float x) { return __int_as_float(__builtin_amdgcn_update_dpp(0, __float_as_int(x), CTRL, 0xf, 0xf, false)); }
__device__ __forceinline__ cf2 cswapneg(cf2 a) { return cf2{a.y, -a.x}; }
__device__ __forceinline__ cf2 cmulv(cf2 a, cf2 w, cf2 wr) { return __builtin_elementwise_fma(cf2{a.y, a.y}, wr, cf2{a.x, a.x} * w); }
__device__ __forceinline__ void dft4v(cf2& a0, cf2& a1, cf2& a2, cf2& a3) {
    const cf2 s02 = a0 + a2, d02 = a0 - a2, s13 = a1 + a3, d13 = a1 - a3, r = cswapneg(d13);
    a0 = s02 + s13; a2 = s02 - s13; a1 = d02 + r; a3 = d02 - r;
}
__device__ __forceinline__ void fft16v(cf2 (&v)[16]) {
#pragma unroll
    for (int m0 = 0; m0 < 4; ++m0) dft4v(v[m0], v[4 + m0], v[8 + m0], v[12 + m0]);
    constexpr float C1 = 0.92387953251128674f, S1 = 0.38268343236508977f, C2 = 0.70710678118654752f;
#define FT16(i, wc_, ws_) v[i] = cmulv(v[i], cf2{wc_, ws_}, cf2{-(ws_), wc_})
    FT16(5, C1, -S1); FT16(6, C2, -C2); FT16(7, S1, -C1);
    FT16(9, C2, -C2); v[10] = cswapneg(v[10]); FT16(11, -C2, -C2);
    FT16(13, S1, -C1); FT16(14, -C2, -C2); FT16(15, -C1, S1);
#undef FT16
#pragma unroll
    for (int q = 0; q < 4; ++q) dft4v(v[4 * q], v[4 * q + 1], v[4 * q + 2], v[4 * q + 3]);
}
struct QuadCtx { cf2 tw[16]; cf2 sg, kA, kB; };
__device__ __forceinline__ void quad_ctx(QuadCtx& Q, int n0) {
    const float n0r = (float)n0 * (1.f / 64.f);
#pragma unroll
    for (int s = 1; s < 16; ++s) { const int q = (s >> 2) + 4 * (s & 3); const float ang = n0r * (float)q; Q.tw[s] = cf2{__builtin_amdgcn_cosf(ang), -__builtin_amdgcn_sinf(ang)}; }
    const float sg = (n0 & 2) ? -1.f : 1.f; Q.sg = cf2{sg, sg};
    Q.kA = (n0 == 0) ? cf2{1.f, 1.f} : (n0 == 2) ? cf2{-1.f, -1.f} : cf2{0.f, 0.f};
    Q.kB = (n0 == 1) ? cf2{1.f, -1.f} : (n0 == 3) ? cf2{-1.f, 1.f} : cf2{0.f, 0.f};
}
template <int CTRL> __device__ __forceinline__ cf2 qperm2(cf2 v) { return cf2{qperm<CTRL>(v.x), qperm<CTRL>(v.y)}; }
__device__ __forceinline__ void fft64_quadv(cf2 (&a)[16], const QuadCtx& Q) {
    fft16v(a);
#pragma unroll
    for (int s = 1; s < 16; ++s) a[s] = cmulv(a[s], Q.tw[s], cf2{-Q.tw[s].y, Q.tw[s].x});
#pragma unroll
    for (int s = 0; s < 16; ++s) {
        const cf2 t = __builtin_elementwise_fma(a[s], Q.sg, qperm2<0x4E>(a[s]));
        const cf2 E = qperm2<0x88>(t), O = qperm2<0xDD>(t);
        a[s] = __builtin_elementwise_fma(cf2{O.y, O.x}, Q.kB, __builtin_elementwise_fma(O, Q.kA, E));
    }
}
__device__ __forceinline__ int fft_row(int l1, int l2) { return 64 * l1 + ((l2 + 2 * (l1 & 3)) & 63); }
__device__ __forceinline__ void ph_fft2(Frame& F, LAS unsigned char* L, int first, int stride) {
    const __amdgpu_buffer_rsrc_t ry = __builtin_amdgcn_make_buffer_rsrc((void*)(F.ws + WS_PROJ + PROJ_Y * 2), (short)0, (int)((size_t)M * 512 * 2), 0x00020000);
    const __amdgpu_buffer_rsrc_t rm = __builtin_amdgcn_make_buffer_rsrc((void*)(F.ws + WS_H), (short)0, (int)((size_t)M * D * 2), 0x00020000);
    LAS unsigned char* IM = L + 131072;
    const int n0 = F.tid & 3, quad = F.tid >> 2, c = quad & 7, qh = quad >> 3;
    QuadCtx Q; quad_ctx(Q, n0);
#define FFT_ITEM(i0_) ((stride == 128) ? (((first & 7) + 8 * (((first >> 3) >> 3) + 2 * ((i0_) >> 7))) * 8 + ((first >> 3) & 7)) : (i0_))
    v4u w[16];
    { const int itf = FFT_ITEM((first < NB * 4 * 8) ? first : 0);
#pragma unroll
      for (int i = 0; i < 16; ++i) w[i] = __builtin_amdgcn_raw_buffer_load_b128(ry, (F.tid + 512 * i) * 16, itf * 131072, 0); }
    for (int it0 = first; it0 < NB * 4 * 8; it0 += stride) {
        const int it = FFT_ITEM(it0);
        const int cb = it & 7, bg = it >> 3, b = bg >> 2, g = bg & 3;
        __syncthreads();
#pragma unroll
        for (int i = 0; i < 16; ++i) { const int q = F.tid + 512 * i, tok = q >> 1; *(LAS v4u*)(L + fft_row(tok >> 6, tok & 63) * 32 + (q & 1) * 16) = w[i]; }
        __syncthreads();
#pragma unroll 1
        for (int ps = 0; ps < 4; ++ps) { const int l2 = 16 * ps + qh; int n0o = n0; asm volatile("" : "+v"(n0o));
            cf2 a[16];
#pragma unroll
            for (int n1 = 0; n1 < 16; ++n1) { const unsigned w = *(const LAS unsigned*)(L + fft_row(4 * n1 + n0o, l2) * 32 + c * 4); a[n1] = cf2{bflo(w), bfhi(w)}; }
            fft64_quadv(a, Q);
            const float l2r = (float)l2 * (1.f / 4096.f);
#pragma unroll
            for (int s = 0; s < 16; ++s) { const int q = (s >> 2) + 4 * (s & 3), l1p = q + 16 * n0o; const float ang = l2r * (float)l1p;
                const cf2 o = cmul(a[s], cf2{__builtin_amdgcn_cosf(ang), -__builtin_amdgcn_sinf(ang)});
                *(LAS unsigned*)(L + fft_row(l1p, l2) * 32 + c * 4) = pk2(o.x, o.y); } }
        __syncthreads();
#pragma unroll 1
        for (int ps = 0; ps < 4; ++ps) { const int l1p = 16 * ps + qh; int n0o = n0; asm volatile("" : "+v"(n0o));
            cf2 a[16];
#pragma unroll
            for (int n1 = 0; n1 < 16; ++n1) { const unsigned w = *(const LAS unsigned*)(L + fft_row(l1p, 4 * n1 + n0o) * 32 + c * 4); a[n1] = cf2{bflo(w), bfhi(w)}; }
            fft64_quadv(a, Q);
#pragma unroll
            for (int s = 0; s < 16; ++s) { const int q = (s >> 2) + 4 * (s & 3), k = q + 16 * n0o;
                *(LAS float*)(L + fft_row(l1p, k) * 32 + c * 4) = a[s].x;
                if (cb == 0 && c == 0) *(LAS unsigned short*)(IM + (l1p + 64 * k) * 2) = (unsigned short)f2bf(a[s].y); } }
        __syncthreads();
        { const int itn = FFT_ITEM((it0 + stride < NB * 4 * 8) ? it0 + stride : it0);
#pragma unroll
          for (int i = 0; i < 16; ++i) w[i] = __builtin_amdgcn_raw_buffer_load_b128(ry, (F.tid + 512 * i) * 16, itn * 131072, 0); }
        const int obase = ((b * SEQ) * D + 512 + g * 128 + 8 * cb) * 2;
#pragma unroll 2
        for (int i = 0; i < 8; ++i) { const int lp = F.tid + 512 * i, m = (SEQ - lp) & (SEQ - 1);
            const LAS unsigned char* rp_ = L + fft_row(lp & 63, lp >> 6) * 32;
            const f32x4 lo = *(const LAS f32x4*)rp_, hi = *(const LAS f32x4*)(rp_ + 16);
            float d0 = lo.x, m0 = lo.x;
            if (cb == 0) { const float rem = *(const LAS float*)(L + fft_row(m & 63, m >> 6) * 32);
                const float iml = bf2f(*(const LAS unsigned short*)(IM + lp * 2)), imm = bf2f(*(const LAS unsigned short*)(IM + m * 2));
                d0 = 0.5f * (lo.x + rem); m0 = 0.5f * (iml + imm); }
            v4u o; o.y = pk2(lo.z, lo.w); o.z = pk2(hi.x, hi.y); o.w = pk2(hi.z, hi.w);
            o.x = pk2(d0, lo.y); __builtin_amdgcn_raw_buffer_store_b128(o, rm, lp * D * 2, obase, 0);
            o.x = pk2(m0, lo.y); __builtin_amdgcn_raw_buffer_store_b128(o, rm, m * D * 2 + 128, obase, 0); }
    }
#undef FFT_ITEM
}
__device__ __forceinline__ void ph_mid(Frame& F) {
    float* vG = (float*)F.lds; float* vA = vG + D; float* vB = vA + D;
    const bf16* mo = (const bf16*)(F.ws + WS_MIXOUT); bf16* hf = (bf16*)(F.ws + WS_H);
    typedef float f32x2 __attribute__((ext_vector_type(2)));
    const f32x2* tm = (const f32x2*)(F.ws + WS_TM);
    f32x2 pre[3];
#pragma unroll
    for (int k = 0; k < 3; ++k) pre[k] = tm[k * (D / 2) + F.tid];
    for (int b = 0; b < NB; ++b) {
        __syncthreads();
#pragma unroll
        for (int k = 0; k < 3; ++k) ((f32x2*)vG)[k * (D / 2) + F.tid] = pre[k];
        __syncthreads();
        if (b + 1 < NB) {
#pragma unroll
            for (int k = 0; k < 3; ++k) pre[k] = tm[(size_t)(b + 1) * 3 * (D / 2) + k * (D / 2) + F.tid]; }
        for (int rb = blockIdx.x; rb < SEQ / 16; rb += F.G) {
            const size_t row0 = (size_t)b * SEQ + (size_t)rb * 16 + 2 * F.wave;
            f32x4 v[2][4], xv[2][4]; float ss[2];
#pragma unroll
            for (int q = 0; q < 2; ++q) { const size_t row = row0 + q;
                const v2u* mr4 = (const v2u*)(mo + row * D) + F.lane; const f32x4* xr = (const f32x4*)(F.x + row * D) + F.lane;
#pragma unroll
                for (int j = 0; j < 4; ++j) { const v2u w = mr4[64 * j]; v[q][j] = (f32x4){bflo(w.x), bfhi(w.x), bflo(w.y), bfhi(w.y)}; xv[q][j] = xr[64 * j]; } }
#pragma unroll
            for (int q = 0; q < 2; ++q) { ss[q] = 0.f;
#pragma unroll
                for (int j = 0; j < 4; ++j) ss[q] += (v[q][j].x * v[q][j].x + v[q][j].y * v[q][j].y) + (v[q][j].z * v[q][j].z + v[q][j].w * v[q][j].w); }
#pragma unroll
            for (int q = 0; q < 2; ++q) { const float rstd = rsqrtf(wave_sum(ss[q]) * (1.f / D) + NORM_EPS); float s1 = 0.f;
#pragma unroll
                for (int j = 0; j < 4; ++j) { const int c0 = 4 * F.lane + 256 * j; const f32x4 g = *(const f32x4*)(vG + c0);
                    v[q][j] = xv[q][j] + v[q][j] * rstd * g; s1 += (v[q][j].x * v[q][j].x + v[q][j].y * v[q][j].y) + (v[q][j].z * v[q][j].z + v[q][j].w * v[q][j].w); }
                ss[q] = s1; }
#pragma unroll
            for (int q = 0; q < 2; ++q) { const float rstd1 = rsqrtf(wave_sum(ss[q]) * (1.f / D) + NORM_EPS); const size_t row = row0 + q;
                unsigned long long* o8 = (unsigned long long*)(hf + row * D) + F.lane; unsigned long long* x8 = (unsigned long long*)((bf16*)(F.ws + WS_X1B) + row * D) + F.lane;
#pragma unroll
                for (int j = 0; j < 4; ++j) { const int c0 = 4 * F.lane + 256 * j; const f32x4 a = *(const f32x4*)(vA + c0), bb = *(const f32x4*)(vB + c0);
                    const f32x4 h = v[q][j] * rstd1 * a + bb;
                    x8[64 * j] = (unsigned long long)pk2(v[q][j].x, v[q][j].y) | ((unsigned long long)pk2(v[q][j].z, v[q][j].w) << 32);
                    o8[64 * j] = (unsigned long long)pk2(h.x, h.y) | ((unsigned long long)pk2(h.z, h.w) << 32); } }
        }
    }
}
__device__ __forceinline__ void ph_gate_table(Frame& F) {
    if ((int)blockIdx.x < 64 && F.tid < 256) { const int b = (int)blockIdx.x >> 2, col = 256 * ((int)blockIdx.x & 3) + F.tid;
        ((float*)(F.ws + WS_TG2))[b * D + col] = F.g_ffn_post[col] * mod_val(F, b, 5, col);
        float* tm = (float*)(F.ws + WS_TM) + (size_t)b * 3 * D;
        tm[col] = F.g_mix_post[col] * mod_val(F, b, 2, col); tm[D + col] = F.g_ffn_pre[col] * (1.f + mod_val(F, b, 4, col)); tm[2 * D + col] = mod_val(F, b, 3, col); }
}
__device__ __forceinline__ void ph_final(Frame& F) {
    float* vG2 = (float*)F.lds; const bf16* ff = (const bf16*)(F.ws + WS_FFN); const bf16* x1b = (const bf16*)(F.ws + WS_X1B);
    __syncthreads();
    { const f32x4* tg = (const f32x4*)(F.ws + WS_TG2);
      for (int i = F.tid; i < NB * D / 4; i += NTHR) ((f32x4*)vG2)[i] = tg[i]; }
    __syncthreads();
    for (int b = 0; b < NB; ++b)
    for (int rb = blockIdx.x; rb < SEQ / 16; rb += F.G) {
        const size_t row0 = (size_t)b * SEQ + (size_t)rb * 16 + 2 * F.wave;
        f32x4 v[2][4], xv[2][4]; float ss[2];
#pragma unroll
        for (int q = 0; q < 2; ++q) { const size_t row = row0 + q;
            const v2u* fr4 = (const v2u*)(ff + row * D) + F.lane; const v2u* xr = (const v2u*)(x1b + row * D) + F.lane;
#pragma unroll
            for (int j = 0; j < 4; ++j) { const v2u w = fr4[64 * j]; v[q][j] = (f32x4){bflo(w.x), bfhi(w.x), bflo(w.y), bfhi(w.y)};
                const v2u w2 = xr[64 * j]; xv[q][j] = (f32x4){bflo(w2.x), bfhi(w2.x), bflo(w2.y), bfhi(w2.y)}; } }
#pragma unroll
        for (int q = 0; q < 2; ++q) { ss[q] = 0.f;
#pragma unroll
            for (int j = 0; j < 4; ++j) ss[q] += (v[q][j].x * v[q][j].x + v[q][j].y * v[q][j].y) + (v[q][j].z * v[q][j].z + v[q][j].w * v[q][j].w); }
#pragma unroll
        for (int q = 0; q < 2; ++q) { const float rstd = rsqrtf(wave_sum(ss[q]) * (1.f / D) + NORM_EPS);
            f32x4* orow = (f32x4*)(F.out + (row0 + q) * D) + F.lane;
#pragma unroll
            for (int j = 0; j < 4; ++j) { const int c0 = 4 * F.lane + 256 * j; const f32x4 g2 = *(const f32x4*)(vG2 + b * D + c0);
                orow[64 * j] = xv[q][j] + v[q][j] * rstd * g2; } }
    }
}
#define XB_TMO      128
#define XB_XCNT(j)  (256  + 64 * (j))
#define XB_XSUB(j)  (1280 + 64 * (j))
#define XB_XGEN(j)  (2304 + 64 * (j))
#define XB_TOP      3328
#define XB_TOPGEN   3392
#define XCD_BAR_WORDS 3456
#define XB_SPIN_CAP (1u << 18)

__device__ __forceinline__ unsigned xb_ld(unsigned* p)              { return __hip_atomic_load(p, __ATOMIC_RELAXED, __HIP_MEMORY_SCOPE_AGENT); }
__device__ __forceinline__ unsigned xb_add(unsigned* p, unsigned v) { return __hip_atomic_fetch_add(p, v, __ATOMIC_RELAXED, __HIP_MEMORY_SCOPE_AGENT); }
__device__ __forceinline__ unsigned xb_xcc_id() { return (unsigned)__builtin_amdgcn_s_getreg((3 << 11) | 20) & 0xFu; }
#define XB_SPIN(cond, bar) do { unsigned _sp = 0; while (cond) { __builtin_amdgcn_s_sleep(1); \
    if ((++_sp & 255u) == 0u) { if (xb_ld(&(bar)[XB_TMO])) break; if (_sp > XB_SPIN_CAP) { atomicAdd(&(bar)[XB_TMO], 1u); break; } } } } while (0)

struct XcdBarrier {
    unsigned* bar; unsigned x;
    volatile LAS unsigned* st;
};

__device__ __forceinline__ XcdBarrier xcd_barrier_post(unsigned* bar, volatile LAS unsigned* st) {
    XcdBarrier b; b.bar = bar; b.x = xb_xcc_id(); b.st = st;
    if (threadIdx.x == 0) (void)xb_add(&bar[XB_XCNT(b.x)], 1u);
    return b;
}
__device__ __forceinline__ void xcd_barrier_complete(unsigned* bar, unsigned x, unsigned& nloc, unsigned& nx) {
    const unsigned G = gridDim.x * gridDim.y * gridDim.z;
    unsigned sum, cnt, mine, sp = 0u;
    for (;;) {
        sum = 0u; cnt = 0u; mine = 0u;
#pragma unroll
        for (unsigned j = 0; j < 16; ++j) { const unsigned c = xb_ld(&bar[XB_XCNT(j)]); sum += c; cnt += (c > 0u) ? 1u : 0u; mine = (j == x) ? c : mine; }
        if (sum == G) break;
        __builtin_amdgcn_s_sleep(1);
        if ((++sp & 255u) == 0u) { if (xb_ld(&bar[XB_TMO])) break; if (sp > XB_SPIN_CAP) { atomicAdd(&bar[XB_TMO], 1u); break; } }
    }
    nloc = mine > 0u ? mine : 1u; nx = cnt > 0u ? cnt : 1u;
}

__device__ __forceinline__ void xcd_barrier(const XcdBarrier& b) {
    asm volatile("s_waitcnt vmcnt(0)" ::: "memory");
    __syncthreads();
    if (threadIdx.x == 0) {
        unsigned* bar = b.bar;
        __builtin_amdgcn_s_waitcnt(0);
        unsigned nloc = b.st[0], nx = b.st[1];
        if (nloc == 0u) { xcd_barrier_complete(bar, b.x, nloc, nx); b.st[0] = nloc; b.st[1] = nx; }
        const unsigned old = xb_add(&bar[XB_XSUB(b.x)], 1u);
        const unsigned gen = old / nloc;
        if (old + 1u == (gen + 1u) * nloc) {
            __builtin_amdgcn_fence(__ATOMIC_RELEASE, "agent");
            asm volatile("s_waitcnt vmcnt(0)" ::: "memory");
            const unsigned og = xb_add(&bar[XB_TOP], 1u);
            const unsigned tg = og / nx;
            if (og + 1u == (tg + 1u) * nx) xb_add(&bar[XB_TOPGEN], 1u);
            else XB_SPIN(xb_ld(&bar[XB_TOPGEN]) == tg, bar);
            __builtin_amdgcn_fence(__ATOMIC_ACQUIRE, "agent");
            asm volatile("s_waitcnt vmcnt(0)" ::: "memory");
        } else {
            XB_SPIN(xb_ld(&bar[XB_TOPGEN]) == gen, bar);
            __builtin_amdgcn_fence(__ATOMIC_ACQUIRE, "agent");
            asm volatile("s_waitcnt vmcnt(0)" ::: "memory");
        }
    }
    __syncthreads();
}

constexpr int CW_BAR = 4096;
constexpr int LDS_BARST = LDS_BYTES - 256;
enum { PH_PREP = 0, PH_NORM1, PH_G1, PH_RSTATE, PH_ROUT, PH_G2, PH_MID, PH_G3, PH_G4, PH_FINAL, PH_COUNT };

__global__ void __launch_bounds__(NTHR, 2) mega(Args args) {
    extern __shared__ __attribute__((aligned(16))) unsigned char lds[];
    Frame F;
    F.lds = lds; F.tid = threadIdx.x; F.lane = F.tid & 63; F.wave = __builtin_amdgcn_readfirstlane(F.tid >> 6);
    F.G = gridDim.x; { const int bx = blockIdx.x; F.vcu = (F.G % 8 == 0) ? (bx % 8) * (F.G / 8) + bx / 8 : bx; }
    F.x = args.in[0]; F.c = args.in[1]; F.ctx = args.in[2]; F.c_ctx = args.in[3]; F.w_ada = args.in[4]; F.b_ada = args.in[5];
    F.g_mix_pre = args.in[6]; F.g_mix_post = args.in[7]; F.g_ffn_pre = args.in[8]; F.g_ffn_post = args.in[9]; F.w_in = args.in[10];
    F.dec_f = args.in[11]; F.dec_b = args.in[12]; F.w_out = args.in[13]; F.w_up = args.in[14]; F.conv_w = args.in[15]; F.conv_b = args.in[16]; F.w_down = args.in[17];
    F.out = args.out; F.ws = args.ws;
    PG8_LAS unsigned char* ldsl = (PG8_LAS unsigned char*)lds;
    const int lo = args.ph_lo, hi = args.ph_hi;
#define IN(k) (lo <= (k) && (k) < hi)
#define REFRESH() do { int t_ = threadIdx.x; asm volatile("" : "+v"(t_)); F.tid = t_; F.lane = t_ & 63; } while (0)
    volatile LAS unsigned* barst = (volatile LAS unsigned*)((LAS unsigned char*)ldsl + LDS_BARST);
    if (threadIdx.x < 2) barst[threadIdx.x] = 0u;
    __syncthreads();
    const XcdBarrier xbar = xcd_barrier_post((unsigned*)(args.ws + WS_CTL) + CW_BAR, barst);
    if (lo < 0) cg::this_grid().sync();
#define SEAM(k) do { if (IN(k) && IN((k) + 1)) xcd_barrier(xbar); } while (0)
    if (IN(PH_PREP)) { REFRESH(); ph_prep_ada(F); }
    SEAM(PH_PREP);
    if (IN(PH_NORM1)) { REFRESH(); ph_gate_table(F); if (blockIdx.x & 1) { REFRESH(); ph_prep_w(F); REFRESH(); ph_norm1(F); } else { REFRESH(); ph_norm1(F); REFRESH(); ph_prep_w(F); } }
    SEAM(PH_NORM1);
    if (IN(PH_G1)) {
        { pg8::Gemm g{(const bf16*)(F.ws + WS_H), (const bf16*)(F.ws + WS_WIN), M, INW, D}; pg8::StaticOrder S; S.init(M, INW, F.G, (int)blockIdx.x, WGM_G1);
          pg8::EpiInProj E{(bf16*)(F.ws + WS_PROJ), 0}; pg8::gemm_phase<pg8::EpiInProj, pg8::StaticOrder, true, true>(ldsl, g, S, E); }
        { pg8::Gemm g{(const bf16*)(F.ws + WS_HCTX), (const bf16*)(F.ws + WS_WIN) + (size_t)RETW * D, MCTX, 2 * RETW, D}; pg8::StaticOrder S; S.init(MCTX, 2 * RETW, F.G, (int)blockIdx.x, WGM_G1);
          pg8::EpiInProj E{(bf16*)(F.ws + WS_CKV), 1}; pg8::gemm_phase<pg8::EpiInProj, pg8::StaticOrder, true, true>(ldsl, g, S, E); }
        if (F.G > 64) { if ((int)blockIdx.x >= 64) { REFRESH(); ph_prep_wrest(F, ((int)blockIdx.x - 64) * NWAVES + F.wave, (F.G - 64) * NWAVES); } }
        else { REFRESH(); ph_prep_wrest(F, (int)blockIdx.x * NWAVES + F.wave, F.G * NWAVES); }
    }
    SEAM(PH_G1);
    if (IN(PH_RSTATE)) { const int half_id = (int)(((blockIdx.x >> 4) << 3) | (blockIdx.x & 7));
        if (F.G != 256) { REFRESH(); for (int ch = blockIdx.x; ch < 128; ch += F.G) ph_ret_states(F, (LAS unsigned char*)ldsl, ch); REFRESH(); ph_fft2(F, (LAS unsigned char*)ldsl, (int)blockIdx.x, F.G); }
        else if (((blockIdx.x >> 3) & 1) == 0) { REFRESH(); ph_ret_states_rs(F, (LAS unsigned char*)ldsl, half_id); }
        else { REFRESH(); ph_fft2(F, (LAS unsigned char*)ldsl, half_id, 128); } }
    SEAM(PH_RSTATE);
    if (IN(PH_ROUT)) { REFRESH(); ph_ret_out(F, (LAS unsigned char*)ldsl); }
    SEAM(PH_ROUT);
    if (IN(PH_G2)) { pg8::Gemm g{(const bf16*)(F.ws + WS_H), (const bf16*)(F.ws + WS_WOUT), M, D, D}; pg8::StaticOrder S; S.init(M, D, F.G, (int)blockIdx.x, WGM_G2);
        pg8::EpiBf16 E{(bf16*)(F.ws + WS_MIXOUT), D}; pg8::gemm_phase<pg8::EpiBf16, pg8::StaticOrder, true, true>(ldsl, g, S, E); }
    SEAM(PH_G2);
    if (IN(PH_MID)) { REFRESH(); ph_mid(F); }
    SEAM(PH_MID);
    if (IN(PH_G3)) { pg8::Gemm g{(const bf16*)(F.ws + WS_H), (const bf16*)(F.ws + WS_WUP), M, NUP, D}; pg8::StaticOrder S; S.init(M, NUP, F.G, (int)blockIdx.x, WGM_G3);
        pg8::EpiUp E{(bf16*)(F.ws + WS_ACT), F.conv_w, F.conv_b}; pg8::gemm_phase<pg8::EpiUp, pg8::StaticOrder, true, true>(ldsl, g, S, E); }
    SEAM(PH_G3);
    if (IN(PH_G4)) { pg8::Gemm g{(const bf16*)(F.ws + WS_ACT), (const bf16*)(F.ws + WS_WDN), M, D, DFF}; pg8::StaticOrder S; S.init(M, D, F.G, (int)blockIdx.x, WGM_G4);
        pg8::EpiBf16 E{(bf16*)(F.ws + WS_FFN), D}; pg8::gemm_phase<pg8::EpiBf16, pg8::StaticOrder, true, true>(ldsl, g, S, E); }
    SEAM(PH_G4);
    if (IN(PH_FINAL)) { REFRESH(); ph_final(F); }
#undef IN
}

extern "C" void kernel_launch(void* const* d_in, const int* in_sizes, int n_in, void* d_out, int out_size, void* d_ws, size_t ws_size, hipStream_t stream) {
    static int grid = 0;
    if (grid == 0) {
        if (n_in != 18 || out_size != M * D || ws_size < WS_END) { fprintf(stderr, "kernel_launch: unexpected shapes n_in %d out %d ws %zu\n", n_in, out_size, ws_size); grid = -1; return; }
        int dev = 0, cus = 0;
        if (hipGetDevice(&dev) != hipSuccess || hipDeviceGetAttribute(&cus, hipDeviceAttributeMultiprocessorCount, dev) != hipSuccess) { grid = -1; return; }
        if (hipFuncSetAttribute((const void*)mega, hipFuncAttributeMaxDynamicSharedMemorySize, LDS_BYTES) != hipSuccess) { fprintf(stderr, "hipFuncSetAttribute failed\n"); grid = -1; return; }
        int per_cu = 0;
        if (hipOccupancyMaxActiveBlocksPerMultiprocessor(&per_cu, (const void*)mega, NTHR, LDS_BYTES) != hipSuccess || per_cu < 1) { fprintf(stderr, "occupancy query: %d\n", per_cu); grid = -1; return; }
        grid = cus * per_cu;
    }
    if (grid < 0) return;
    if (hipMemsetAsync((char*)d_ws + WS_CTL, 0, 65536, stream) != hipSuccess) { fprintf(stderr, "memset failed\n"); return; }
    Args a{};
    for (int i = 0; i < 18; ++i) a.in[i] = (const float*)d_in[i];
    a.out = (float*)d_out; a.ws = (unsigned char*)d_ws;
#if MK_ONE_LAUNCH
    a.ph_lo = 0; a.ph_hi = PH_COUNT;
    void* kargs[] = {&a};
    hipError_t e = hipLaunchCooperativeKernel((const void*)mega, dim3(grid), dim3(NTHR), kargs, LDS_BYTES, stream);
    if (e != hipSuccess) fprintf(stderr, "cooperative launch failed: %s (grid %d)\n", hipGetErrorString(e), grid);
#else
    for (int ph = 0; ph < PH_COUNT; ++ph) { a.ph_lo = ph; a.ph_hi = ph + 1; hipLaunchKernelGGL(mega, dim3(grid), dim3(NTHR), LDS_BYTES, stream, a); }
#endif
}
```

Measured before the change: 1.943 ms.

## Prescale conv table, precompute decay table, swizzle LDS, DPP reductions, simplify barrier

Bundles many unrelated micro-optimizations. The conv weights and bias for the up-projection epilogue are pre-scaled once into a workspace table, and retention decay factors come from a per-head LDS table instead of a per-element exp2. Several LDS layouts are changed: the K/T tiles get XOR swizzling, V gets a padded pitch and the FFT rows get a 65 pitch. Also included are a DPP-based wave reduction, fast silu, table staging moved after the first global loads so their latency overlaps, and a grid barrier that spins on the counter instead of a separate generation word. This reduces ALU work, bank conflicts and barrier traffic, but the barrier change and the layout changes carry correctness risk.

```diff
diff --git a/kernel.hip b/kernel.hip
--- a/kernel.hip
+++ b/kernel.hip
@@ -125,25 +125,24 @@
     return r; }
 struct EpiUp {
     static constexpr bool PERM = true, AFTER_DRAIN = false, PERMA = true, HAS_PREFETCH = true;
-    bf16_t* O; const float* cw; const float* cb;
+    bf16_t* O; const float* ct;
     typedef float f32x2 __attribute__((ext_vector_type(2)));
     typedef unsigned u32x2 __attribute__((ext_vector_type(2)));
     static constexpr int CONV_LDS = STAGE_BYTES;
     __device__ __forceinline__ void prefetch(PG8_LAS unsigned char* lds, const Unit& u, int wid, int lane, int ui) const {
         if (wid < 4) { const int q = wid * 64 + lane, vec = q >> 5, part = q & 31; constexpr int NUPc = 5632, DFFc = 2816;
-            const float* src = ((vec & 3) == 3 ? cb : cw + (vec & 3) * NUPc) + (vec >> 2) * DFFc + u.pn * HALF + part * 4;
+            const float* src = ct + (vec & 3) * NUPc + (vec >> 2) * DFFc + u.pn * HALF + part * 4;
             __builtin_amdgcn_global_load_lds((const unsigned*)src, (PG8_LAS unsigned*)(lds + CONV_LDS + (ui & 1) * 4096 + wid * 1024), 16, 0, 0); }
     }
     static __device__ __forceinline__ f32x2 fma2(f32x2 a, f32x2 b, f32x2 c) { return __builtin_elementwise_fma(a, b, c); }
     __device__ __forceinline__ void run(const f32x4 (&acc)[2][2][4][2], const Unit& u, int wr, int wc, int fr, int fq, PG8_LAS unsigned char* lds, int ui) const {
         constexpr int DFFc = 2816;
-        const float SA = -1.4426950408889634f, SB = -0.6931471805599453f;
         u32x2 keep[2][4];
 #pragma unroll
         for (int n = 0; n < 2; ++n) {
             const PG8_LAS f32x4* cv = (const PG8_LAS f32x4*)(lds + CONV_LDS + (ui & 1) * 4096 + (wc * 32 + 8 * fq + 4 * n) * 4);
-            const f32x4 wa0 = cv[0] * SA, wa1 = cv[32] * SA, wa2 = cv[64] * SA, ba = cv[96] * SA;
-            const f32x4 wb0 = cv[128] * SB, wb1 = cv[160] * SB, wb2 = cv[192] * SB, bb = cv[224] * SB;
+            const f32x4 wa0 = cv[0], wa1 = cv[32], wa2 = cv[64], ba = cv[96];
+            const f32x4 wb0 = cv[128], wb1 = cv[160], wb2 = cv[192], bb = cv[224];
 #pragma unroll
             for (int ai = 0; ai < 2; ++ai) {
                 bf16_t* rowp = O + (size_t)(u.pm * BM + ai * HALF + wr * 64 + 4 * fr) * DFFc + (u.pn * HALF + wc * 32 + 8 * fq);
@@ -318,6 +317,7 @@
 constexpr size_t WS_CTL = 0, CTL_ZERO_BYTES = 1 * MiB;
 constexpr size_t WS_TG2 = 256 * 1024;
 constexpr size_t WS_TM = 384 * 1024;
+constexpr size_t WS_CONVT = 600 * 1024;
 constexpr size_t WS_MODP = 1 * MiB;
 constexpr size_t WS_WIN = 5 * MiB, WS_WOUT = 10 * MiB, WS_WUP = 12 * MiB, WS_WDN = 23 * MiB;
 constexpr size_t WS_SCTX = 29 * MiB;
@@ -344,11 +344,16 @@
 __device__ __forceinline__ float bf2f(unsigned short b) { return __builtin_bit_cast(float, ((unsigned)b) << 16); }
 __device__ __forceinline__ float bflo(unsigned w) { return __builtin_bit_cast(float, w << 16); }
 __device__ __forceinline__ float bfhi(unsigned w) { return __builtin_bit_cast(float, w & 0xffff0000u); }
-__device__ __forceinline__ float silu_f(float x) { return x / (1.f + __expf(-x)); }
+__device__ __forceinline__ float silu_f(float x) { return x * __builtin_amdgcn_rcpf(1.f + __builtin_amdgcn_exp2f(-1.4426950408889634f * x)); }
+template <int CTRL, int ROWMASK> __device__ __forceinline__ float dpp_add(float v) { return v + __int_as_float(__builtin_amdgcn_update_dpp(0, __float_as_int(v), CTRL, ROWMASK, 0xf, true)); }
 __device__ __forceinline__ float wave_sum(float v) {
-#pragma unroll
-    for (int o = 1; o < 64; o <<= 1) v += __shfl_xor(v, o);
-    return v;
+    v = dpp_add<0xB1, 0xf>(v);
+    v = dpp_add<0x4E, 0xf>(v);
+    v = dpp_add<0x141, 0xf>(v);
+    v = dpp_add<0x140, 0xf>(v);
+    v = dpp_add<0x142, 0xa>(v);
+    v = dpp_add<0x143, 0xc>(v);
+    return __int_as_float(__builtin_amdgcn_readlane(__float_as_int(v), 63));
 }
 
 struct Args { const float* in[18]; float* out; unsigned char* ws; int ph_lo, ph_hi; };
@@ -472,10 +477,7 @@
     for (int grp = blockIdx.x; grp < M / 256; grp += F.G) {
         const int mr = grp / 16;
         __syncthreads();
-        for (int col = F.tid; col < D; col += NTHR) { const float gp = F.g_mix_pre[col];
-            vA[col] = gp * (1.f + mod_val(F, mr, 1, col)); vB[col] = mod_val(F, mr, 0, col);
-            vAc[col] = gp * (1.f + mod_val(F, 16, 1, col)); vBc[col] = mod_val(F, 16, 0, col); }
-        __syncthreads();
+        bool staged = false;
         for (int r = 2 * F.wave; r < 256 + 16; r += 2 * NWAVES) {
             const bool is_ctx = r >= 256;
             const float* src = is_ctx ? F.ctx + ((size_t)grp * 16 + (r - 256)) * D : F.x + ((size_t)grp * 256 + r) * D;
@@ -486,6 +488,11 @@
             for (int q = 0; q < 2; ++q) { const f32x4* xr = (const f32x4*)(src + (size_t)q * D) + F.lane;
 #pragma unroll
                 for (int j = 0; j < 4; ++j) v[q][j] = xr[64 * j]; }
+            if (!staged) { staged = true;
+                for (int col = F.tid; col < D; col += NTHR) { const float gp = F.g_mix_pre[col];
+                    vA[col] = gp * (1.f + mod_val(F, mr, 1, col)); vB[col] = mod_val(F, mr, 0, col);
+                    vAc[col] = gp * (1.f + mod_val(F, 16, 1, col)); vBc[col] = mod_val(F, 16, 0, col); }
+                __syncthreads(); }
 #pragma unroll
             for (int q = 0; q < 2; ++q) { ss[q] = 0.f;
 #pragma unroll
@@ -650,7 +657,9 @@
     const __amdgpu_buffer_rsrc_t rm = __builtin_amdgcn_make_buffer_rsrc((void*)(F.ws + WS_H), (short)0, (int)((size_t)M * D * 2), 0x00020000);
     const int w = F.wave, l = F.lane, fq = l >> 4, g = l >> 4, q = (l & 15) >> 2, p = l & 3, li = l & 15;
     constexpr int TB = 128 * RET_KP;
-    LAS unsigned char* Kt = L; LAS unsigned char* Vt = L + TB; LAS unsigned char* Tf = L + 2 * TB; LAS unsigned char* Tb = L + 3 * TB;
+    constexpr int VP = 288;
+    constexpr int TS = 128 * 256;
+    LAS unsigned char* Kt = L; LAS unsigned char* Tf = L + TS; LAS unsigned char* Tb = L + 2 * TS; LAS unsigned char* Vt = L + 3 * TS;
     const int iloc = 16 * w + li;
     v4u r0[4], r1[4];
     int vkv[4], vst[4];
@@ -663,37 +672,39 @@
         _Pragma("unroll") for (int ks = 0; ks < 4; ++ks) dst[ks] = __builtin_amdgcn_raw_buffer_load_b128(rp, vq + ks * 64, s0_, 0); } while (0)
     v4u Qn[4];
     if ((int)blockIdx.x < NB * NH * 32) { R2_ISSUE_KV((int)blockIdx.x); R2_ISSUE_Q((int)blockIdx.x, Qn); }
+    LAS float* DT = (LAS float*)(L + 3 * TS + 128 * VP);
+    int hmk = -1;
     for (int item = blockIdx.x; item < NB * NH * 32; item += F.G) {
         const int n = item & 31, h = (item >> 5) & 3, b = item >> 7;
         const size_t tok0 = (size_t)b * SEQ + n * 128;
-        int ilo = iloc; asm volatile("" : "+v"(ilo));
         const float l2f = log_gamma(F.dec_f, h) * 1.4426950408889634f, l2b = log_gamma(F.dec_b, h) * 1.4426950408889634f;
+        if (h != hmk) { hmk = h; if (F.tid < 255) { const int dd = 127 - F.tid; DT[F.tid] = __builtin_amdgcn_exp2f(dd >= 0 ? (float)dd * l2f : (float)(-dd) * l2b); } }
         bf16x8 Qf[4];
 #pragma unroll
         for (int ks = 0; ks < 4; ++ks) Qf[ks] = __builtin_bit_cast(bf16x8, Qn[ks]);
 #pragma unroll
-        for (int i = 0; i < 4; ++i) { const int qi = F.tid + 512 * i, off = (qi >> 4) * RET_KP + (qi & 15) * 16; *(LAS v4u*)(Kt + off) = r0[i]; *(LAS v4u*)(Vt + off) = r1[i]; }
+        for (int i = 0; i < 4; ++i) { const int qi = F.tid + 512 * i, off = (qi >> 4) * 256 + ((((qi & 15) ^ (qi >> 4)) & 15) << 4); *(LAS v4u*)(Kt + off) = r0[i]; *(LAS v4u*)(Vt + (qi >> 4) * VP + (qi & 15) * 16) = r1[i]; }
         __syncthreads();
         v4u r2[4], r3[4];
         { const int sf = ((((b * NH + h) * 2 + 0) * 32 + n) << 15), sb = ((((b * NH + h) * 2 + 1) * 32 + n) << 15);
 #pragma unroll
           for (int i = 0; i < 4; ++i) { r2[i] = __builtin_amdgcn_raw_buffer_load_b128(rs, vst[i], sf, 0); r3[i] = __builtin_amdgcn_raw_buffer_load_b128(rs, vst[i], sb, 0); } }
         bf16x8 Pk[4];
+        const LAS float* dtl = DT + (127 - iloc + 4 * fq);
 #pragma unroll
         for (int hv = 0; hv < 2; ++hv) {
             pg8::f32x4 st[4];
 #pragma unroll
             for (int m4 = 0; m4 < 4; ++m4) { const int mf = 4 * hv + m4; st[m4] = (pg8::f32x4){0.f, 0.f, 0.f, 0.f};
 #pragma unroll
-                for (int ks = 0; ks < 4; ++ks) { const bf16x8 A = *(const LAS bf16x8*)(Kt + (16 * mf + li) * RET_KP + (32 * ks + 8 * fq) * 2);
+                for (int ks = 0; ks < 4; ++ks) { const bf16x8 A = *(const LAS bf16x8*)(Kt + (16 * mf + li) * 256 + (((4 * ks + fq) ^ li) << 4));
                     st[m4] = __builtin_amdgcn_mfma_f32_16x16x32_bf16(A, Qf[ks], st[m4], 0, 0, 0); } }
 #pragma unroll
             for (int s2 = 0; s2 < 2; ++s2) { const int s = 2 * hv + s2; float v[8];
 #pragma unroll
                 for (int hh = 0; hh < 2; ++hh)
 #pragma unroll
-                    for (int r = 0; r < 4; ++r) { const int j = 32 * s + 16 * hh + 4 * fq + r; const int dd = ilo - j;
-                        const float dm = exp2f(dd >= 0 ? (float)dd * l2f : (float)(-dd) * l2b); v[4 * hh + r] = st[2 * s2 + hh][r] * dm; }
+                    for (int r = 0; r < 4; ++r) v[4 * hh + r] = st[2 * s2 + hh][r] * dtl[32 * s + 16 * hh + r];
                 v4u pkd; pkd.x = pk2(v[0], v[1]); pkd.y = pk2(v[2], v[3]); pkd.z = pk2(v[4], v[5]); pkd.w = pk2(v[6], v[7]);
                 Pk[s] = __builtin_bit_cast(bf16x8, pkd); }
             asm volatile("" ::: "memory");
@@ -702,15 +713,15 @@
 #pragma unroll
         for (int mf = 0; mf < 8; ++mf) { pg8::f32x4 o = (pg8::f32x4){0.f, 0.f, 0.f, 0.f};
 #pragma unroll
-            for (int s = 0; s < 4; ++s) { LAS unsigned char* va = Vt + (32 * s + 4 * g + q) * RET_KP + (16 * mf + 4 * p) * 2;
-                const bf16x8 A = tr2(va, va + 16 * RET_KP);
+            for (int s = 0; s < 4; ++s) { LAS unsigned char* va = Vt + (32 * s + 4 * g + q) * VP + (16 * mf + 4 * p) * 2;
+                const bf16x8 A = tr2(va, va + 16 * VP);
                 o = __builtin_amdgcn_mfma_f32_16x16x32_bf16(A, Pk[s], o, 0, 0, 0); }
             ot[mf] = o; }
 #pragma unroll
-        for (int i = 0; i < 4; ++i) { const int qi = F.tid + 512 * i, off = (qi >> 4) * RET_KP + (qi & 15) * 16; *(LAS v4u*)(Tf + off) = r2[i]; *(LAS v4u*)(Tb + off) = r3[i]; }
+        for (int i = 0; i < 4; ++i) { const int qi = F.tid + 512 * i, off = (qi >> 4) * 256 + ((((qi & 15) ^ (qi >> 4)) & 15) << 4); *(LAS v4u*)(Tf + off) = r2[i]; *(LAS v4u*)(Tb + off) = r3[i]; }
         __syncthreads();
         if (item + F.G < NB * NH * 32) { R2_ISSUE_KV(item + F.G); R2_ISSUE_Q(item + F.G, Qn); }
-        const float xf = exp2f((float)(iloc + 1) * l2f), xb = exp2f((float)(128 - iloc) * l2b);
+        const float xf = __builtin_amdgcn_exp2f((float)(iloc + 1) * l2f), xb = __builtin_amdgcn_exp2f((float)(128 - iloc) * l2b);
         const int sg = (((b * NH + h) * SEQ + n * 128) * DH) * 2 + (int)(3 * QKVG_T * 2), so = (int)((tok0 * D + h * DH) * 2);
         v2u gw[8];
 #pragma unroll
@@ -720,8 +731,8 @@
         for (int mf = 0; mf < 8; ++mf) {
             pg8::f32x4 c1 = (pg8::f32x4){0.f, 0.f, 0.f, 0.f}, c2 = c1;
 #pragma unroll
-            for (int ks = 0; ks < 4; ++ks) { const bf16x8 Af = *(const LAS bf16x8*)(Tf + (16 * mf + li) * RET_KP + (32 * ks + 8 * fq) * 2);
-                const bf16x8 Ab = *(const LAS bf16x8*)(Tb + (16 * mf + li) * RET_KP + (32 * ks + 8 * fq) * 2);
+            for (int ks = 0; ks < 4; ++ks) { const bf16x8 Af = *(const LAS bf16x8*)(Tf + (16 * mf + li) * 256 + (((4 * ks + fq) ^ li) << 4));
+                const bf16x8 Ab = *(const LAS bf16x8*)(Tb + (16 * mf + li) * 256 + (((4 * ks + fq) ^ li) << 4));
                 c1 = __builtin_amdgcn_mfma_f32_16x16x32_bf16(Af, Qf[ks], c1, 0, 0, 0);
                 c2 = __builtin_amdgcn_mfma_f32_16x16x32_bf16(Ab, Qf[ks], c2, 0, 0, 0); }
             const pg8::f32x4 o = ot[mf] + c1 * xf + c2 * xb; ot[mf] = o; ss += (o[0] * o[0] + o[1] * o[1]) + (o[2] * o[2] + o[3] * o[3]);
@@ -778,11 +789,11 @@
         a[s] = __builtin_elementwise_fma(cf2{O.y, O.x}, Q.kB, __builtin_elementwise_fma(O, Q.kA, E));
     }
 }
-__device__ __forceinline__ int fft_row(int l1, int l2) { return 64 * l1 + ((l2 + 2 * (l1 & 3)) & 63); }
+__device__ __forceinline__ int fft_row(int l1, int l2) { return 65 * l1 + ((l2 + 2 * (l1 & 3)) & 63); }
 __device__ __forceinline__ void ph_fft2(Frame& F, LAS unsigned char* L, int first, int stride) {
     const __amdgpu_buffer_rsrc_t ry = __builtin_amdgcn_make_buffer_rsrc((void*)(F.ws + WS_PROJ + PROJ_Y * 2), (short)0, (int)((size_t)M * 512 * 2), 0x00020000);
     const __amdgpu_buffer_rsrc_t rm = __builtin_amdgcn_make_buffer_rsrc((void*)(F.ws + WS_H), (short)0, (int)((size_t)M * D * 2), 0x00020000);
-    LAS unsigned char* IM = L + 131072;
+    LAS unsigned char* IM = L + 65 * 64 * 32;
     const int n0 = F.tid & 3, quad = F.tid >> 2, c = quad & 7, qh = quad >> 3;
     QuadCtx Q; quad_ctx(Q, n0);
 #define FFT_ITEM(i0_) ((stride == 128) ? (((first & 7) + 8 * (((first >> 3) >> 3) + 2 * ((i0_) >> 7))) * 8 + ((first >> 3) & 7)) : (i0_))
@@ -846,22 +857,23 @@
     f32x2 pre[3];
 #pragma unroll
     for (int k = 0; k < 3; ++k) pre[k] = tm[k * (D / 2) + F.tid];
+#define MID_TABLE() do { __syncthreads(); _Pragma("unroll") for (int k = 0; k < 3; ++k) ((f32x2*)vG)[k * (D / 2) + F.tid] = pre[k]; __syncthreads(); \
+        if (b + 1 < NB) { _Pragma("unroll") for (int k = 0; k < 3; ++k) pre[k] = tm[(size_t)(b + 1) * 3 * (D / 2) + k * (D / 2) + F.tid]; } } while (0)
     for (int b = 0; b < NB; ++b) {
-        __syncthreads();
-#pragma unroll
-        for (int k = 0; k < 3; ++k) ((f32x2*)vG)[k * (D / 2) + F.tid] = pre[k];
-        __syncthreads();
-        if (b + 1 < NB) {
-#pragma unroll
-            for (int k = 0; k < 3; ++k) pre[k] = tm[(size_t)(b + 1) * 3 * (D / 2) + k * (D / 2) + F.tid]; }
+        bool staged = false;
         for (int rb = blockIdx.x; rb < SEQ / 16; rb += F.G) {
             const size_t row0 = (size_t)b * SEQ + (size_t)rb * 16 + 2 * F.wave;
-            f32x4 v[2][4], xv[2][4]; float ss[2];
+            f32x4 v[2][4], xv[2][4]; float ss[2]; v2u mw[2][4];
 #pragma unroll
             for (int q = 0; q < 2; ++q) { const size_t row = row0 + q;
                 const v2u* mr4 = (const v2u*)(mo + row * D) + F.lane; const f32x4* xr = (const f32x4*)(F.x + row * D) + F.lane;
 #pragma unroll
-                for (int j = 0; j < 4; ++j) { const v2u w = mr4[64 * j]; v[q][j] = (f32x4){bflo(w.x), bfhi(w.x), bflo(w.y), bfhi(w.y)}; xv[q][j] = xr[64 * j]; } }
+                for (int j = 0; j < 4; ++j) { mw[q][j] = mr4[64 * j]; xv[q][j] = xr[64 * j]; } }
+            if (!staged) { MID_TABLE(); staged = true; }
+#pragma unroll
+            for (int q = 0; q < 2; ++q)
+#pragma unroll
+                for (int j = 0; j < 4; ++j) { const v2u w = mw[q][j]; v[q][j] = (f32x4){bflo(w.x), bfhi(w.x), bflo(w.y), bfhi(w.y)}; }
 #pragma unroll
             for (int q = 0; q < 2; ++q) { ss[q] = 0.f;
 #pragma unroll
@@ -881,30 +893,42 @@
                     x8[64 * j] = (unsigned long long)pk2(v[q][j].x, v[q][j].y) | ((unsigned long long)pk2(v[q][j].z, v[q][j].w) << 32);
                     o8[64 * j] = (unsigned long long)pk2(h.x, h.y) | ((unsigned long long)pk2(h.z, h.w) << 32); } }
         }
-    }
+        if (!staged) MID_TABLE();
+    }
+#undef MID_TABLE
 }
 __device__ __forceinline__ void ph_gate_table(Frame& F) {
     if ((int)blockIdx.x < 64 && F.tid < 256) { const int b = (int)blockIdx.x >> 2, col = 256 * ((int)blockIdx.x & 3) + F.tid;
         ((float*)(F.ws + WS_TG2))[b * D + col] = F.g_ffn_post[col] * mod_val(F, b, 5, col);
         float* tm = (float*)(F.ws + WS_TM) + (size_t)b * 3 * D;
         tm[col] = F.g_mix_post[col] * mod_val(F, b, 2, col); tm[D + col] = F.g_ffn_pre[col] * (1.f + mod_val(F, b, 4, col)); tm[2 * D + col] = mod_val(F, b, 3, col); }
+    if ((int)blockIdx.x >= 64 && (int)blockIdx.x < 64 + 44) { const int idx = ((int)blockIdx.x - 64) * NTHR + F.tid, vec = idx / NUP, col = idx - vec * NUP;
+        const float v_ = (vec < 3) ? F.conv_w[vec * NUP + col] : F.conv_b[col];
+        ((float*)(F.ws + WS_CONVT))[idx] = v_ * ((col < DFF) ? -1.4426950408889634f : -0.6931471805599453f); }
 }
 __device__ __forceinline__ void ph_final(Frame& F) {
     float* vG2 = (float*)F.lds; const bf16* ff = (const bf16*)(F.ws + WS_FFN); const bf16* x1b = (const bf16*)(F.ws + WS_X1B);
     __syncthreads();
-    { const f32x4* tg = (const f32x4*)(F.ws + WS_TG2);
-      for (int i = F.tid; i < NB * D / 4; i += NTHR) ((f32x4*)vG2)[i] = tg[i]; }
-    __syncthreads();
+    bool staged = false;
+#define FIN_TABLE() do { const f32x4* tg = (const f32x4*)(F.ws + WS_TG2); f32x4 t_[NB * D / 4 / NTHR]; \
+        _Pragma("unroll") for (int i = 0; i < NB * D / 4 / NTHR; ++i) t_[i] = tg[F.tid + NTHR * i]; \
+        _Pragma("unroll") for (int i = 0; i < NB * D / 4 / NTHR; ++i) ((f32x4*)vG2)[F.tid + NTHR * i] = t_[i]; \
+        __syncthreads(); } while (0)
     for (int b = 0; b < NB; ++b)
     for (int rb = blockIdx.x; rb < SEQ / 16; rb += F.G) {
         const size_t row0 = (size_t)b * SEQ + (size_t)rb * 16 + 2 * F.wave;
-        f32x4 v[2][4], xv[2][4]; float ss[2];
+        f32x4 v[2][4], xv[2][4]; float ss[2]; v2u rf[2][4], rx[2][4];
 #pragma unroll
         for (int q = 0; q < 2; ++q) { const size_t row = row0 + q;
             const v2u* fr4 = (const v2u*)(ff + row * D) + F.lane; const v2u* xr = (const v2u*)(x1b + row * D) + F.lane;
 #pragma unroll
-            for (int j = 0; j < 4; ++j) { const v2u w = fr4[64 * j]; v[q][j] = (f32x4){bflo(w.x), bfhi(w.x), bflo(w.y), bfhi(w.y)};
-                const v2u w2 = xr[64 * j]; xv[q][j] = (f32x4){bflo(w2.x), bfhi(w2.x), bflo(w2.y), bfhi(w2.y)}; } }
+            for (int j = 0; j < 4; ++j) { rf[q][j] = fr4[64 * j]; rx[q][j] = xr[64 * j]; } }
+        if (!staged) { FIN_TABLE(); staged = true; }
+#pragma unroll
+        for (int q = 0; q < 2; ++q)
+#pragma unroll
+            for (int j = 0; j < 4; ++j) { const v2u w = rf[q][j]; v[q][j] = (f32x4){bflo(w.x), bfhi(w.x), bflo(w.y), bfhi(w.y)};
+                const v2u w2 = rx[q][j]; xv[q][j] = (f32x4){bflo(w2.x), bfhi(w2.x), bflo(w2.y), bfhi(w2.y)}; }
 #pragma unroll
         for (int q = 0; q < 2; ++q) { ss[q] = 0.f;
 #pragma unroll
@@ -916,13 +940,13 @@
             for (int j = 0; j < 4; ++j) { const int c0 = 4 * F.lane + 256 * j; const f32x4 g2 = *(const f32x4*)(vG2 + b * D + c0);
                 orow[64 * j] = xv[q][j] + v[q][j] * rstd * g2; } }
     }
+    if (!staged) FIN_TABLE();
+#undef FIN_TABLE
 }
 #define XB_TMO      128
 #define XB_XCNT(j)  (256  + 64 * (j))
 #define XB_XSUB(j)  (1280 + 64 * (j))
-#define XB_XGEN(j)  (2304 + 64 * (j))
 #define XB_TOP      3328
-#define XB_TOPGEN   3392
 #define XCD_BAR_WORDS 3456
 #define XB_SPIN_CAP (1u << 18)
 
@@ -970,13 +994,11 @@
             __builtin_amdgcn_fence(__ATOMIC_RELEASE, "agent");
             asm volatile("s_waitcnt vmcnt(0)" ::: "memory");
             const unsigned og = xb_add(&bar[XB_TOP], 1u);
-            const unsigned tg = og / nx;
-            if (og + 1u == (tg + 1u) * nx) xb_add(&bar[XB_TOPGEN], 1u);
-            else XB_SPIN(xb_ld(&bar[XB_TOPGEN]) == tg, bar);
+            if (og + 1u != (gen + 1u) * nx) XB_SPIN(xb_ld(&bar[XB_TOP]) < (gen + 1u) * nx, bar);
             __builtin_amdgcn_fence(__ATOMIC_ACQUIRE, "agent");
             asm volatile("s_waitcnt vmcnt(0)" ::: "memory");
         } else {
-            XB_SPIN(xb_ld(&bar[XB_TOPGEN]) == gen, bar);
+            XB_SPIN(xb_ld(&bar[XB_TOP]) < (gen + 1u) * nx, bar);
             __builtin_amdgcn_fence(__ATOMIC_ACQUIRE, "agent");
             asm volatile("s_waitcnt vmcnt(0)" ::: "memory");
         }
@@ -1033,7 +1055,7 @@
     if (IN(PH_MID)) { REFRESH(); ph_mid(F); }
     SEAM(PH_MID);
     if (IN(PH_G3)) { pg8::Gemm g{(const bf16*)(F.ws + WS_H), (const bf16*)(F.ws + WS_WUP), M, NUP, D}; pg8::StaticOrder S; S.init(M, NUP, F.G, (int)blockIdx.x, WGM_G3);
-        pg8::EpiUp E{(bf16*)(F.ws + WS_ACT), F.conv_w, F.conv_b}; pg8::gemm_phase<pg8::EpiUp, pg8::StaticOrder, true, true>(ldsl, g, S, E); }
+        pg8::EpiUp E{(bf16*)(F.ws + WS_ACT), (const float*)(F.ws + WS_CONVT)}; pg8::gemm_phase<pg8::EpiUp, pg8::StaticOrder, true, true>(ldsl, g, S, E); }
     SEAM(PH_G3);
     if (IN(PH_G4)) { pg8::Gemm g{(const bf16*)(F.ws + WS_ACT), (const bf16*)(F.ws + WS_WDN), M, D, DFF}; pg8::StaticOrder S; S.init(M, D, F.G, (int)blockIdx.x, WGM_G4);
         pg8::EpiBf16 E{(bf16*)(F.ws + WS_FFN), D}; pg8::gemm_phase<pg8::EpiBf16, pg8::StaticOrder, true, true>(ldsl, g, S, E); }
```

New measurement: 1.910 ms, median of 3. No clear change (-1.7%).
